# Kernel tuning notes

Measured on AMD Instinct MI355X. Metric: run time of the kernel, lower is better.

## Reference

```python
import jax
import jax.numpy as jnp
from jax import lax

D_MODEL = 2048
BATCH = 16
SEQ = 2048
DEPTH = 4

GRID_W = 64
CTX_LEN = 256
N_MIXERS = 2
N_RWKV = (DEPTH + N_MIXERS - 1) // N_MIXERS
N_MLSTM = DEPTH // N_MIXERS
N_DIRS = 2
NORM_EPS = 1e-6

RWKV_HEAD = 64
RWKV_HEADS = D_MODEL // RWKV_HEAD
DECAY_LORA = 96
ICLR_LORA = 96
VRES_LORA = 64
GATE_LORA = 256
RWKV_GN_EPS = RWKV_HEAD * 1e-5

MLSTM_HEADS = 8
MLSTM_DV = D_MODEL // MLSTM_HEADS
MLSTM_DK = MLSTM_DV // 2
MLSTM_QK = MLSTM_HEADS * MLSTM_DK
MLSTM_V = MLSTM_HEADS * MLSTM_DV
MLSTM_PROJ = 2 * MLSTM_QK + 2 * MLSTM_V + N_DIRS * 2 * MLSTM_HEADS
CHUNK = 64
GATE_CAP = 15.0

D_FF = ((8 * D_MODEL + 767) // 768) * 256


def _rmsnorm(x, g):
    x32 = x.astype(jnp.float32)
    y = x32 * lax.rsqrt(jnp.mean(x32 * x32, axis=-1, keepdims=True) + NORM_EPS)
    return (y * g.astype(jnp.float32)).astype(x.dtype)


def _head_layernorm(y, n_heads, eps):
    shp = y.shape
    y32 = y.astype(jnp.float32).reshape(shp[:-1] + (n_heads, shp[-1] // n_heads))
    mu = jnp.mean(y32, axis=-1, keepdims=True)
    var = jnp.mean(jnp.square(y32 - mu), axis=-1, keepdims=True)
    return ((y32 - mu) * lax.rsqrt(var + eps)).reshape(shp)


def _grid_shift(h):
    b, t, d = h.shape
    rows = t // GRID_W
    q = d // 4
    g = h.reshape(b, rows, GRID_W, d)
    left = jnp.pad(g[:, :, :-1, :q], ((0, 0), (0, 0), (1, 0), (0, 0)))
    right = jnp.pad(g[:, :, 1:, q:2 * q], ((0, 0), (0, 0), (0, 1), (0, 0)))
    up = jnp.pad(g[:, :-1, :, 2 * q:3 * q], ((0, 0), (1, 0), (0, 0), (0, 0)))
    down = jnp.pad(g[:, 1:, :, 3 * q:], ((0, 0), (0, 1), (0, 0), (0, 0)))
    return jnp.concatenate([left, right, up, down], axis=-1).reshape(b, t, d)


def _seq_shift(h):
    half = h.shape[-1] // 2
    prev = jnp.pad(h[:, :-1, :half], ((0, 0), (1, 0), (0, 0)))
    nxt = jnp.pad(h[:, 1:, half:], ((0, 0), (0, 1), (0, 0)))
    return jnp.concatenate([prev, nxt], axis=-1)


def _dwconv_grid(u, w, bias):
    b, t, ch = u.shape
    rows = t // GRID_W
    y = lax.conv_general_dilated(u.reshape(b, rows, GRID_W, ch), w[:, :, None, :].astype(u.dtype),
                                 (1, 1), 'SAME', dimension_numbers=('NHWC', 'HWIO', 'NHWC'),
                                 feature_group_count=ch)
    return y.reshape(b, t, ch) + bias


def _dwconv_seq(u, w, bias):
    ch = u.shape[-1]
    y = lax.conv_general_dilated(u, w[:, None, :].astype(u.dtype), (1,), 'SAME',
                                 dimension_numbers=('NWC', 'WIO', 'NWC'), feature_group_count=ch)
    return y + bias


def _to_dirs(c_fwd, x_fwd, c_bwd, x_bwd):
    fwd = jnp.concatenate([c_fwd, x_fwd], axis=1)
    bwd = jnp.concatenate([jnp.flip(c_bwd, 1), jnp.flip(x_bwd, 1)], axis=1)
    return jnp.stack([fwd, bwd], axis=0)


def _from_dirs(y, l):
    yf, yb = y[0], y[1]
    return (yf[:, :l] + jnp.flip(yb[:, :l], 1), yf[:, l:] + jnp.flip(yb[:, l:], 1))


def _swiglu(h, w_in, w_out):
    u = h @ w_in
    return (jax.nn.silu(u[..., :D_FF]) * u[..., D_FF:]) @ w_out


def _rwkv7_scan(r, decay, k, v, z, b):
    nz, nb, tt, nh, n = r.shape
    tfirst = lambda a: jnp.moveaxis(a, 2, 0).astype(jnp.float32)

    def step(s, inp):
        r_t, w_t, k_t, v_t, z_t, b_t = inp
        sz = jnp.einsum('zbhvk,zbhk->zbhv', s, z_t)
        s = s * w_t[..., None, :] + sz[..., :, None] * b_t[..., None, :] + v_t[..., :, None] * k_t[..., None, :]
        return s, jnp.einsum('zbhvk,zbhk->zbhv', s, r_t)

    s0 = jnp.zeros((nz, nb, nh, n, n), jnp.float32)
    _, y = lax.scan(step, s0, (tfirst(r), tfirst(decay), tfirst(k), tfirst(v), tfirst(z), tfirst(b)))
    return jnp.moveaxis(y, 0, 2)


def _rwkv7_project(h, xx, p, v_first):
    xr, xw, xk, xv, xa, xg = [h + xx * p['mu'][n] for n in range(6)]
    r = xr @ p['w_r']
    k = xk @ p['w_k']
    v = xv @ p['w_v']
    if v_first is not None:
        v = v + (v_first - v) * jax.nn.sigmoid(p['v0'] + (xv @ p['v1']) @ p['v2'])
    w_pre = p['w0'][:, None, None, :] + jnp.einsum(
        'zbtr,zrd->zbtd', jnp.tanh(jnp.einsum('btd,zdr->zbtr', xw, p['w1'])), p['w2'])
    decay = jnp.exp(-jnp.exp(-jax.nn.softplus(-w_pre.astype(jnp.float32)) - 0.5))
    a = jax.nn.sigmoid(p['a0'][:, None, None, :] + jnp.einsum(
        'zbtr,zrd->zbtd', jnp.einsum('btd,zdr->zbtr', xa, p['a1']), p['a2']))
    g = jax.nn.sigmoid(xg @ p['g1']) @ p['g2']
    kk = (k * p['k_k']).astype(jnp.float32).reshape(k.shape[:-1] + (RWKV_HEADS, RWKV_HEAD))
    kk = (kk / jnp.maximum(jnp.linalg.norm(kk, axis=-1, keepdims=True), 1e-12)).reshape(k.shape).astype(k.dtype)
    k_mod = k * (1 + (a - 1) * p['k_a'])
    return r, decay, k_mod, v, -kk, kk * a, g


def _rwkv7_mixer(hx, hc, p, v_first, need_ctx):
    nb, t, d = hx.shape
    l = hc.shape[1]
    vf_c, vf_x = (None, None) if v_first is None else v_first
    rx, dx, kx, vx, zx, bx, gx = _rwkv7_project(hx, _grid_shift(hx) - hx, p, vf_x)
    rc, dc, kc, vc, zc, bc, gc = _rwkv7_project(hc, _seq_shift(hc) - hc, p, vf_c)
    heads = lambda a: a.reshape(a.shape[:-1] + (RWKV_HEADS, RWKV_HEAD))
    shared = lambda u_c, u_x: heads(_to_dirs(u_c, u_x, u_c, u_x))
    split = lambda u_c, u_x: heads(_to_dirs(u_c[0], u_x[0], u_c[1], u_x[1]))
    y = _rwkv7_scan(shared(rc, rx), split(dc, dx), split(kc, kx), shared(vc, vx), shared(zc, zx), split(bc, bx))
    y_c, y_x = _from_dirs(y.reshape(N_DIRS, nb, l + t, d), l)

    def readout(y_s, r, k_mod, v, g):
        yn = _head_layernorm(y_s, RWKV_HEADS, RWKV_GN_EPS) * p['ln_w'] + p['ln_b']
        rk = heads(r[None] * k_mod * p['r_k'].reshape(-1)).sum(-1).sum(0)
        bonus = (rk[..., None] * heads(v)).reshape(v.shape)
        return ((yn + bonus) * g).astype(hx.dtype) @ p['w_o']

    out_x = readout(y_x, rx, kx, vx, gx)
    out_c = readout(y_c, rc, kc, vc, gc) if need_ctx else None
    return out_x, out_c, (vc, vx)


def _mlstm_chunkwise(q, k, v, ig, lf):
    nz, nb, tt, nh, dk = q.shape
    dv = v.shape[-1]
    nc = tt // CHUNK

    def chunks(a):
        a = a.astype(jnp.float32).reshape((nz, nb, nc, CHUNK, nh) + a.shape[4:])
        return jnp.swapaxes(jnp.moveaxis(a, 2, 0), 3, 4)

    causal = jnp.tril(jnp.ones((CHUNK, CHUNK), dtype=bool))

    def step(carry, inp):
        c_st, n_st, m_st = carry
        qc, kc, vc, ic, fc = inp
        bcum = jnp.cumsum(fc, axis=-1)
        log_d = jnp.where(causal, bcum[..., :, None] - bcum[..., None, :] + ic[..., None, :], -jnp.inf)
        log_inter = bcum + m_st[..., None]
        m_t = jnp.maximum(log_inter, jnp.max(log_d, axis=-1))
        s = jnp.einsum('zbhtd,zbhjd->zbhtj', qc, kc) * jnp.exp(log_d - m_t[..., None])
        w_inter = jnp.exp(log_inter - m_t)
        num = w_inter[..., None] * jnp.einsum('zbhtd,zbhde->zbhte', qc, c_st) + jnp.einsum('zbhtj,zbhje->zbhte', s, vc)
        den = w_inter * jnp.einsum('zbhtd,zbhd->zbht', qc, n_st) + jnp.sum(s, axis=-1)
        h_out = num / jnp.maximum(jnp.abs(den), jnp.exp(-m_t))[..., None]
        b_end = bcum[..., -1]
        a_j = b_end[..., None] - bcum + ic
        m_new = jnp.maximum(b_end + m_st, jnp.max(a_j, axis=-1))
        wk = jnp.exp(a_j - m_new[..., None])[..., None] * kc
        dec = jnp.exp(b_end + m_st - m_new)
        c_st = dec[..., None, None] * c_st + jnp.einsum('zbhjd,zbhje->zbhde', wk, vc)
        n_st = dec[..., None] * n_st + jnp.sum(wk, axis=-2)
        return (c_st, n_st, m_new), h_out

    init = (jnp.zeros((nz, nb, nh, dk, dv), jnp.float32), jnp.zeros((nz, nb, nh, dk), jnp.float32),
            jnp.zeros((nz, nb, nh), jnp.float32))
    _, hs = lax.scan(step, init, (chunks(q), chunks(k), chunks(v), chunks(ig), chunks(lf)))
    hs = jnp.moveaxis(jnp.swapaxes(hs, 3, 4), 0, 2)
    return hs.reshape(nz, nb, tt, nh, dv).astype(v.dtype)


def _mlstm_mixer(hx, hc, p, need_ctx):
    nb, t, d = hx.shape
    l = hc.shape[1]

    def project(h, conv):
        u = h @ p['w_in']
        qk = jax.nn.silu(conv(u[..., :2 * MLSTM_QK]))
        v = u[..., 2 * MLSTM_QK:2 * MLSTM_QK + MLSTM_V]
        o = u[..., 2 * MLSTM_QK + MLSTM_V:2 * MLSTM_QK + 2 * MLSTM_V]
        gates = u[..., 2 * MLSTM_QK + 2 * MLSTM_V:].reshape(u.shape[:-1] + (N_DIRS, 2, MLSTM_HEADS)) + p['b_gate']
        gates = GATE_CAP * jnp.tanh(gates.astype(jnp.float32) / GATE_CAP)
        q = qk[..., :MLSTM_QK] * (MLSTM_DK ** -0.5)
        k = qk[..., MLSTM_QK:]
        return q, k, v, o, gates[..., 0, :], jax.nn.log_sigmoid(gates[..., 1, :])

    qx, kx, vx, ox, ix, fx = project(hx, lambda a: _dwconv_grid(a, p['conv_w'], p['conv_b']))
    qc, kc, vc, oc, ic, fc = project(hc, lambda a: _dwconv_seq(a, p['conv_w'][1], p['conv_b']))
    hd = lambda a, dh: a.reshape(a.shape[:-1] + (MLSTM_HEADS, dh))
    q = hd(_to_dirs(qc, qx, qc, qx), MLSTM_DK)
    k = hd(_to_dirs(kc, kx, kc, kx), MLSTM_DK)
    v = hd(_to_dirs(vc, vx, vc, vx), MLSTM_DV)
    ig = _to_dirs(ic[:, :, 0], ix[:, :, 0], ic[:, :, 1], ix[:, :, 1])
    lf = _to_dirs(fc[:, :, 0], fx[:, :, 0], fc[:, :, 1], fx[:, :, 1])
    h = _mlstm_chunkwise(q, k, v, ig, lf).reshape(N_DIRS, nb, l + t, MLSTM_V)
    h_c, h_x = _from_dirs(h, l)

    def readout(h_s, o):
        hn = _head_layernorm(h_s, MLSTM_HEADS, NORM_EPS) * p['norm_w']
        return (hn * jax.nn.sigmoid(o.astype(jnp.float32))).astype(hx.dtype) @ p['w_out']

    out_x = readout(h_x, ox)
    out_c = readout(h_c, oc) if need_ctx else None
    return out_x, out_c


def setup_inputs(seed: int = 0) -> dict:
    key = jax.random.key(seed)
    ks = iter(jax.random.split(key, 64))
    d = D_MODEL
    na, nbl = N_RWKV, N_MLSTM
    nrm = lambda shape, scale: jax.random.normal(next(ks), shape, jnp.float32) * scale
    uni = lambda shape, lo, hi: jax.random.uniform(next(ks), shape, jnp.float32, lo, hi)
    b_gate = jnp.stack([nrm((nbl, N_DIRS, MLSTM_HEADS), 0.1),
                        uni((nbl, N_DIRS, MLSTM_HEADS), 3.0, 6.0)], axis=2)
    return {
        'x': nrm((BATCH, SEQ, d), 1.0),
        'c': nrm((BATCH, d), 1.0),
        'ctx': nrm((BATCH, CTX_LEN, d), 1.0),
        'c_ctx': nrm((d,), 1.0),
        'mod_w': nrm((DEPTH, d, 6 * d), 0.5 * d ** -0.5),
        'mod_b': nrm((DEPTH, 6 * d), 0.02),
        'norm_g': 1.0 + nrm((DEPTH, 2, d), 0.02),
        'final_g': 1.0 + nrm((d,), 0.02),
        'rwkv_mu': uni((na, 6, d), 0.0, 1.0),
        'rwkv_w_r': nrm((na, d, d), d ** -0.5),
        'rwkv_w_k': nrm((na, d, d), d ** -0.5),
        'rwkv_w_v': nrm((na, d, d), d ** -0.5),
        'rwkv_w_o': nrm((na, d, d), d ** -0.5),
        'rwkv_w0': uni((na, N_DIRS, d), -6.0, -0.5),
        'rwkv_w1': nrm((na, N_DIRS, d, DECAY_LORA), d ** -0.5),
        'rwkv_w2': nrm((na, N_DIRS, DECAY_LORA, d), 0.5 * DECAY_LORA ** -0.5),
        'rwkv_a0': nrm((na, N_DIRS, d), 0.3),
        'rwkv_a1': nrm((na, N_DIRS, d, ICLR_LORA), d ** -0.5),
        'rwkv_a2': nrm((na, N_DIRS, ICLR_LORA, d), 0.5 * ICLR_LORA ** -0.5),
        'rwkv_g1': nrm((na, d, GATE_LORA), d ** -0.5),
        'rwkv_g2': nrm((na, GATE_LORA, d), GATE_LORA ** -0.5),
        'rwkv_k_k': 0.85 + nrm((na, d), 0.02),
        'rwkv_k_a': 1.0 + nrm((na, d), 0.02),
        'rwkv_r_k': nrm((na, RWKV_HEADS, RWKV_HEAD), 0.1),
        'rwkv_ln_w': 1.0 + nrm((na, d), 0.02),
        'rwkv_ln_b': nrm((na, d), 0.02),
        'rwkv_v0': nrm((na - 1, d), 0.3),
        'rwkv_v1': nrm((na - 1, d, VRES_LORA), d ** -0.5),
        'rwkv_v2': nrm((na - 1, VRES_LORA, d), 0.5 * VRES_LORA ** -0.5),
        'mlstm_w_in': nrm((nbl, d, MLSTM_PROJ), d ** -0.5),
        'mlstm_b_gate': b_gate,
        'mlstm_conv_w': nrm((nbl, 3, 3, 2 * MLSTM_QK), 1.0 / 3.0),
        'mlstm_conv_b': nrm((nbl, 2 * MLSTM_QK), 0.02),
        'mlstm_norm_w': 1.0 + nrm((nbl, MLSTM_V), 0.02),
        'mlstm_w_out': nrm((nbl, MLSTM_V, d), MLSTM_V ** -0.5),
        'ffn_w_in': nrm((DEPTH, d, 2 * D_FF), d ** -0.5),
        'ffn_w_out': nrm((DEPTH, D_FF, d), D_FF ** -0.5),
    }


def reference(x, c, ctx, c_ctx, mod_w, mod_b, norm_g, final_g,
              rwkv_mu, rwkv_w_r, rwkv_w_k, rwkv_w_v, rwkv_w_o, rwkv_w0, rwkv_w1, rwkv_w2,
              rwkv_a0, rwkv_a1, rwkv_a2, rwkv_g1, rwkv_g2, rwkv_k_k, rwkv_k_a, rwkv_r_k,
              rwkv_ln_w, rwkv_ln_b, rwkv_v0, rwkv_v1, rwkv_v2,
              mlstm_w_in, mlstm_b_gate, mlstm_conv_w, mlstm_conv_b, mlstm_norm_w, mlstm_w_out,
              ffn_w_in, ffn_w_out):
    v_first = None
    for i in range(DEPTH):
        last = i == DEPTH - 1
        j = i // N_MIXERS
        mod_x = jax.nn.silu(c) @ mod_w[i] + mod_b[i]
        mod_c = jax.nn.silu(c_ctx) @ mod_w[i] + mod_b[i]
        sh1, sc1, gt1, sh2, sc2, gt2 = jnp.split(mod_x[:, None, :], 6, axis=-1)
        csh1, csc1, cgt1, csh2, csc2, cgt2 = jnp.split(mod_c, 6, axis=-1)
        hx = _rmsnorm(x, norm_g[i, 0]) * (1 + sc1) + sh1
        hc = _rmsnorm(ctx, norm_g[i, 0]) * (1 + csc1) + csh1
        if i % N_MIXERS == 0:
            p = {'mu': rwkv_mu[j], 'w_r': rwkv_w_r[j], 'w_k': rwkv_w_k[j], 'w_v': rwkv_w_v[j],
                 'w_o': rwkv_w_o[j], 'w0': rwkv_w0[j], 'w1': rwkv_w1[j], 'w2': rwkv_w2[j],
                 'a0': rwkv_a0[j], 'a1': rwkv_a1[j], 'a2': rwkv_a2[j], 'g1': rwkv_g1[j], 'g2': rwkv_g2[j],
                 'k_k': rwkv_k_k[j], 'k_a': rwkv_k_a[j], 'r_k': rwkv_r_k[j],
                 'ln_w': rwkv_ln_w[j], 'ln_b': rwkv_ln_b[j]}
            if j > 0:
                p['v0'] = rwkv_v0[j - 1]
                p['v1'] = rwkv_v1[j - 1]
                p['v2'] = rwkv_v2[j - 1]
            out_x, out_c, v_pair = _rwkv7_mixer(hx, hc, p, v_first if j > 0 else None, not last)
            if j == 0:
                v_first = v_pair
        else:
            p = {'w_in': mlstm_w_in[j], 'b_gate': mlstm_b_gate[j], 'conv_w': mlstm_conv_w[j],
                 'conv_b': mlstm_conv_b[j], 'norm_w': mlstm_norm_w[j], 'w_out': mlstm_w_out[j]}
            out_x, out_c = _mlstm_mixer(hx, hc, p, not last)
        x = x + gt1 * out_x
        hx = _rmsnorm(x, norm_g[i, 1]) * (1 + sc2) + sh2
        x = x + gt2 * _swiglu(hx, ffn_w_in[i], ffn_w_out[i])
        if not last:
            ctx = ctx + cgt1 * out_c
            hc = _rmsnorm(ctx, norm_g[i, 1]) * (1 + csc2) + csh2
            ctx = ctx + cgt2 * _swiglu(hc, ffn_w_in[i], ffn_w_out[i])
    return _rmsnorm(x, final_g)
```

## Files before the change

### kernel.hip

```cpp
#include <hip/hip_runtime.h>
#include <cstdio>
#include <cstdint>

#define LAS __attribute__((address_space(3)))
#define GAS __attribute__((address_space(1)))
typedef unsigned short bf16_t;
typedef short bf16x8 __attribute__((ext_vector_type(8)));
typedef short bf16x4 __attribute__((ext_vector_type(4)));
typedef float f32x4 __attribute__((ext_vector_type(4)));
typedef float f32x2 __attribute__((ext_vector_type(2)));
typedef unsigned u32x4 __attribute__((ext_vector_type(4)));
typedef unsigned u32x2 __attribute__((ext_vector_type(2)));
#define LDS_WAIT() asm volatile("s_waitcnt lgkmcnt(0)" ::: "memory")
#define VM_WAIT() asm volatile("s_waitcnt vmcnt(0)" ::: "memory")

constexpr int D = 2048, NB = 16, SEQ = 2048, CTXL = 256, SROW = 2304, T = NB * SROW;
constexpr int NGRP = 2, BG = 8, TG = BG * SROW;
constexpr int DFF = 5632;
constexpr int RH = 32;
constexpr int MH = 8, MDV = 256, MDK = 128, MPROJ = 6176, ULD = 6144;
constexpr int MODLD = 6 * D;
constexpr int NIN = 37;
enum { I_X = 0, I_C, I_CTX, I_CCTX, I_MODW, I_MODB, I_NORMG, I_FINALG, I_MU, I_WR, I_WK, I_WV, I_WO, I_W0, I_W1, I_W2, I_A0, I_A1, I_A2, I_G1, I_G2, I_KK, I_KA, I_RK, I_LNW, I_LNB,
       I_V0, I_V1, I_V2, I_MWIN, I_BGATE, I_CONVW, I_CONVB, I_MNORMW, I_MWOUT, I_FWIN, I_FWOUT };

constexpr size_t MiB = 1u << 20;
constexpr size_t WS_CTL = 0, CTL_ZERO_BYTES = 1 * MiB;
constexpr size_t WS_MOD = 1 * MiB;
constexpr size_t WS_XRES = 5 * MiB;
constexpr size_t WS_VF = 293 * MiB;
constexpr size_t WS_WMIX = 437 * MiB;
constexpr size_t WS_WFFN = 479 * MiB;
constexpr size_t WS_ACT = 545 * MiB;
constexpr size_t WS_END = WS_ACT + 977 * MiB;
static_assert(WS_END <= (size_t)1536 * MiB, "ws");
constexpr size_t WM_R = 0, WM_K = 8 * MiB, WM_V = 16 * MiB, WM_O = 24 * MiB, WM_W1 = 32 * MiB, WM_A1 = 33 * MiB, WM_G1 = 34 * MiB, WM_V1 = 35 * MiB,
                 WM_W2 = 36 * MiB, WM_A2 = 38 * MiB, WM_G2 = 40 * MiB, WM_V2 = 41 * MiB;
constexpr size_t WM_MIN = 0, WM_MOUT = 25 * MiB;
constexpr size_t WF_IN = 0, WF_OUT = 44 * MiB;
constexpr size_t SLOT = 72 * MiB;
constexpr size_t AR_MIX = 0;
constexpr size_t AR_H = 432 * MiB;
constexpr size_t AR_R = 432 * MiB, AR_K = 504 * MiB, AR_V = 576 * MiB;
constexpr size_t AR_LORA = 648 * MiB;
constexpr size_t AR_Y = 684 * MiB;
constexpr size_t AR_RK = 828 * MiB;
constexpr size_t AR_AO = 833 * MiB;
constexpr size_t AM_HB = 0, AM_U = 144 * MiB, AM_QK = 576 * MiB, AM_HZ1 = 720 * MiB, AM_G = 864 * MiB;
constexpr size_t AF_H2 = 0, AF_U = 144 * MiB;

constexpr int LDS_BYTES = 147456;
constexpr int LDSCTL_OFF = LDS_BYTES - 256;

__device__ __forceinline__ float bf2f(bf16_t b) { return __uint_as_float(((unsigned)b) << 16); }
typedef __bf16 bf16x2n_t __attribute__((ext_vector_type(2)));
__device__ __forceinline__ unsigned pk2(float lo, float hi) { const f32x2 v = {lo, hi}; return __builtin_bit_cast(unsigned, __builtin_convertvector(v, bf16x2n_t)); }
__device__ __forceinline__ unsigned f2bf(float f) { return pk2(f, f) & 0xffffu; }
__device__ __forceinline__ unsigned pk2a(float lo, float hi) { unsigned r; asm("v_cvt_pk_bf16_f32 %0, %1, %2" : "=v"(r) : "v"(lo), "v"(hi)); return r; }
__device__ __forceinline__ unsigned f2bfa(float f) { return pk2a(f, f) & 0xffffu; }
__device__ __forceinline__ float lo_bf(unsigned w) { return __uint_as_float(w << 16); }
__device__ __forceinline__ float hi_bf(unsigned w) { return __uint_as_float(w & 0xffff0000u); }
__device__ __forceinline__ float sigmoidf_(float x) { return __builtin_amdgcn_rcpf(1.0f + __expf(-x)); }
__device__ __forceinline__ float tanhf_(float x) { return 1.0f - 2.0f * __builtin_amdgcn_rcpf(1.0f + __expf(2.0f * x)); }
__device__ __forceinline__ float siluf_(float x) { return x * __builtin_amdgcn_rcpf(1.0f + __expf(-x)); }
template <int CTRL> __device__ __forceinline__ float dpp_(float v) { return __int_as_float(__builtin_amdgcn_update_dpp(0, __float_as_int(v), CTRL, 0xF, 0xF, true)); }
__device__ __forceinline__ float rl_(float v, int k) { return __int_as_float(__builtin_amdgcn_readlane(__float_as_int(v), k)); }
__device__ __forceinline__ float sum8_(float v) { v += dpp_<0xB1>(v); v += dpp_<0x4E>(v); v += dpp_<0x141>(v); return v; }
__device__ __forceinline__ float sum16_(float v) { v = sum8_(v); v += dpp_<0x140>(v); return v; }
__device__ __forceinline__ float wave_sum_dpp(float v) { v = sum16_(v); return (rl_(v, 0) + rl_(v, 16)) + (rl_(v, 32) + rl_(v, 48)); }
__device__ __forceinline__ float wave_sum(float v) { return wave_sum_dpp(v); }
__device__ __forceinline__ float shfl_xor_(float v, int mask, int lane) { return __int_as_float(__builtin_amdgcn_ds_bpermute((lane ^ mask) << 2, __float_as_int(v))); }

#define XB_TMO      128
#define XB_XCNT(j)  (256  + 64 * (j))
#define XB_XSUB(j)  (1280 + 64 * (j))
#define XB_XGEN(j)  (2304 + 64 * (j))
#define XB_TOP      3328
#define XB_TOPGEN   3392
#define XCD_BAR_WORDS 3456
#define XB_SPIN_CAP (1u << 24)

__device__ __forceinline__ unsigned xb_ld(unsigned* p)              { return __hip_atomic_load(p, __ATOMIC_RELAXED, __HIP_MEMORY_SCOPE_AGENT); }
__device__ __forceinline__ unsigned xb_add(unsigned* p, unsigned v) { return __hip_atomic_fetch_add(p, v, __ATOMIC_RELAXED, __HIP_MEMORY_SCOPE_AGENT); }
__device__ __forceinline__ unsigned xb_xcc_id() { return (unsigned)__builtin_amdgcn_s_getreg((3 << 11) | 20) & 0xFu; }
#define XB_SPIN(cond, bar) do { unsigned _sp = 0; while (cond) { __builtin_amdgcn_s_sleep(1); \
    if ((++_sp & 255u) == 0u) { if (xb_ld(&(bar)[XB_TMO])) break; if (_sp > XB_SPIN_CAP) { atomicAdd(&(bar)[XB_TMO], 1u); break; } } } } while (0)

struct XcdBarrier { unsigned* bar; unsigned x; volatile LAS unsigned* st; };

__device__ __forceinline__ XcdBarrier xcd_barrier_post(unsigned* bar, volatile LAS unsigned* st) {
    XcdBarrier b; b.bar = bar; b.x = xb_xcc_id(); b.st = st;
    if (threadIdx.x == 0) (void)xb_add(&bar[XB_XCNT(b.x)], 1u);
    return b;
}
__device__ __forceinline__ void xcd_barrier_complete(unsigned* bar, unsigned x, unsigned& nloc, unsigned& nx) {
    const unsigned G = gridDim.x * gridDim.y * gridDim.z;
    unsigned sum, cnt, mine, sp = 0u;
    for (;;) {
        sum = 0u; cnt = 0u; mine = 0u;
#pragma unroll
        for (unsigned j = 0; j < 16; ++j) { const unsigned c = xb_ld(&bar[XB_XCNT(j)]); sum += c; cnt += (c > 0u) ? 1u : 0u; mine = (j == x) ? c : mine; }
        if (sum == G) break;
        __builtin_amdgcn_s_sleep(1);
        if ((++sp & 255u) == 0u) { if (xb_ld(&bar[XB_TMO])) break; if (sp > XB_SPIN_CAP) { atomicAdd(&bar[XB_TMO], 1u); break; } }
    }
    nloc = mine > 0u ? mine : 1u; nx = cnt > 0u ? cnt : 1u;
}
__device__ __forceinline__ void xcd_barrier(const XcdBarrier& b) {
    asm volatile("s_waitcnt vmcnt(0)" ::: "memory");
    __syncthreads();
    if (threadIdx.x == 0) {
        unsigned* bar = b.bar;
        __builtin_amdgcn_s_waitcnt(0);
        unsigned nloc = b.st[0], nx = b.st[1];
        if (nloc == 0u) { xcd_barrier_complete(bar, b.x, nloc, nx); b.st[0] = nloc; b.st[1] = nx; }
        const unsigned old = xb_add(&bar[XB_XSUB(b.x)], 1u);
        const unsigned gen = old / nloc;
        if (old + 1u == (gen + 1u) * nloc) {
            __builtin_amdgcn_fence(__ATOMIC_RELEASE, "agent");
            asm volatile("s_waitcnt vmcnt(0)" ::: "memory");
            const unsigned og = xb_add(&bar[XB_TOP], 1u);
            const unsigned tg = og / nx;
            if (og + 1u == (tg + 1u) * nx) xb_add(&bar[XB_TOPGEN], 1u);
            else XB_SPIN(xb_ld(&bar[XB_TOPGEN]) == tg, bar);
            __builtin_amdgcn_fence(__ATOMIC_ACQUIRE, "agent");
            xb_add(&bar[XB_XGEN(b.x)], 1u);
            asm volatile("s_waitcnt vmcnt(0)" ::: "memory");
        } else {
            XB_SPIN(xb_ld(&bar[XB_XGEN(b.x)]) == gen, bar);
            __builtin_amdgcn_fence(__ATOMIC_ACQUIRE, "agent");
            asm volatile("s_waitcnt vmcnt(0)" ::: "memory");
        }
    }
    __syncthreads();
}
#ifndef GP_ALIGN
#define GP_ALIGN true
#endif
#ifndef GP_SP2
#define GP_SP2 true
#endif
namespace pg8 {
constexpr int BM = 256, BK = 64, HALF = 128, HTB = HALF * BK * 2  , STAGE_BYTES = 8 * HTB, NXCD = 8, WGM = 8;

__host__ __device__ __forceinline__ int lds_byte(int r, int c) { const int st = (r >> 4) * 2 + (c >> 5), rr = r & 15, cc = c & 31, ob = rr * 64 + cc * 2; return st * 1024 + (ob ^ (((ob >> 9) & 1) << 5)); }
__host__ __device__ __forceinline__ void stage_rc(int b, int& R, int& C) { const int st = b / 1024, sb = b % 1024, swz = sb ^ (((sb >> 9) & 1) << 5); R = (st >> 1) * 16 + swz / 64; C = (st & 1) * 32 + (swz % 64) / 2; }
__host__ __device__ __forceinline__ int perm32(int rho) { const int n = rho >> 4, i = rho & 15; return 8 * (i >> 2) + 4 * n + (i & 3); }

struct Unit { int pm, pn; };
struct Gemm { const bf16_t* A; const bf16_t* Bt; int M, N, K; };

struct StaticOrder {
    int nM, nN, nwg, G, c, skip;
    __host__ __device__ void init(int M, int N, int G_, int c_, int skip_ = 0) { nM = M / BM; nN = N / BM; nwg = nM * nN; G = G_; c = c_; skip = skip_; }
    __host__ __device__ bool next(int i, Unit& u) const {
        const long L = (long)i * G + c; if (L >= nwg) return false;
        int wgid = (int)L; { const int q = nwg / NXCD, r = nwg % NXCD, xcd = wgid % NXCD, off = wgid / NXCD; wgid = (xcd < r ? xcd * (q + 1) : r * (q + 1) + (xcd - r) * q) + off; }
        const int nig = WGM * nN, gid = wgid / nig, fm = gid * WGM, gsz = (nM - fm) < WGM ? (nM - fm) : WGM;
        u.pm = fm + ((wgid % nig) % gsz); u.pn = (wgid % nig) / gsz; if (skip) u.pm += (u.pm >> 3) + 1; return true;
    }
    __device__ __forceinline__ void a_ready(const Unit&) const {}
    __device__ __forceinline__ void done(const Unit&) const {}
};
__device__ __forceinline__ unsigned cvt_pk_bf16(float lo, float hi) { unsigned r; asm volatile("v_cvt_pk_bf16_f32 %0, %1, %2" : "=v"(r) : "v"(lo), "v"(hi)); return r; }
template <class Epi, class Sched, bool ALIGN_EPI = false, bool SP2 = false>
__device__ __forceinline__ void gemm_phase(LAS unsigned char* lds, const Gemm g, const Sched& S, const Epi& E) {
    int tid_ = threadIdx.x; asm volatile("" : "+v"(tid_));
    const int tid = tid_, wid = __builtin_amdgcn_readfirstlane(tid >> 6), lane = tid & 63, wr = wid >> 2, wc = wid & 3, fr = lane & 15, fq = lane >> 4;
    const int K = g.K, nt = K / BK;
    unsigned voffA[2], voffB[2];
#pragma unroll
    for (int i = 0; i < 2; ++i) { int R, C; stage_rc(tid * 16 + i * 8192, R, C); const int Rb = E.perm() ? ((R & ~31) + perm32(R & 31)) : R;
        voffA[i] = (unsigned)(R * K + C) * 2u; voffB[i] = (unsigned)(Rb * K + C) * 2u; }
    const size_t kstep = (size_t)(BK * 2);
    const size_t hstep = (size_t)HALF * K * 2;
    const size_t tstep = 2 * hstep;
    const unsigned ldsw = (unsigned)wid * 1024u;
    const int aoff = lds_byte(wr * 64 + fr, fq * 8), boff = lds_byte(wc * 32 + fr, fq * 8);
#define PG8_SA(b, h) (((b) * 2 + (h)) * HTB)
#define PG8_SB(b, h) ((4 + (b) * 2 + (h)) * HTB)
#define PG8_STAGE(bufoff, gbase, voff) do { _Pragma("unroll") for (int _i = 0; _i < 2; ++_i) \
        __builtin_amdgcn_global_load_lds((const unsigned*)((const char*)(gbase) + (voff)[_i]), (LAS unsigned*)(lds + (bufoff) + ldsw + _i * 8192), 16, 0, 0); } while (0)
#define PG8_LDA(dst, b, h) do { _Pragma("unroll") for (int m = 0; m < 4; ++m) _Pragma("unroll") for (int k = 0; k < 2; ++k) dst[m][k] = *(const LAS bf16x8*)(lds + PG8_SA(b, h) + aoff + m * 2048 + k * 1024); } while (0)
#define PG8_LDB(dst, b, h) do { _Pragma("unroll") for (int n = 0; n < 2; ++n) _Pragma("unroll") for (int k = 0; k < 2; ++k) dst[n][k] = *(const LAS bf16x8*)(lds + PG8_SB(b, h) + boff + n * 2048 + k * 1024); } while (0)
#define PG8_MMA(ai, bj, At, Bt) do { __builtin_amdgcn_s_setprio(1); _Pragma("unroll") for (int m = 0; m < 4; ++m) _Pragma("unroll") for (int n = 0; n < 2; ++n) _Pragma("unroll") for (int k = 0; k < 2; ++k) \
        acc[ai][bj][m][n] = __builtin_amdgcn_mfma_f32_16x16x32_bf16(Bt[n][k], At[m][k], acc[ai][bj][m][n], 0, 0, 0); __builtin_amdgcn_s_setprio(0); } while (0)
#define PG8_WAIT_V(n) asm volatile("s_waitcnt vmcnt(" #n ")" ::: "memory")
#define PG8_WAIT_L(n) asm volatile("s_waitcnt lgkmcnt(" #n ")" ::: "memory")
#define PG8_BAR __builtin_amdgcn_s_barrier()
#define PG8_SCHED __builtin_amdgcn_sched_barrier(0)
    Unit cur, nxt; int ui = 0;
    if (!S.next(0, cur)) return;
    f32x4 acc[2][2][4][2];
#pragma unroll
    for (int a = 0; a < 2; ++a)
#pragma unroll
        for (int b = 0; b < 2; ++b)
#pragma unroll
            for (int m = 0; m < 4; ++m)
#pragma unroll
                for (int n = 0; n < 2; ++n) acc[a][b][m][n] = (f32x4){0.f, 0.f, 0.f, 0.f};
    bf16x8 At[4][2], B0[2][2], B1[2][2];
    const char* cA = (const char*)g.A + (size_t)cur.pm * tstep; const char* cB = (const char*)g.Bt + (size_t)cur.pn * tstep;
    S.a_ready(cur);
    if constexpr (SP2) {
        PG8_STAGE(PG8_SB(0, 0), cB, voffB); PG8_STAGE(PG8_SB(0, 1), cB + hstep, voffB); PG8_STAGE(PG8_SA(0, 0), cA, voffA); PG8_STAGE(PG8_SA(0, 1), cA + hstep, voffA);
        if (wr == 1) PG8_BAR;
        PG8_WAIT_V(2); PG8_BAR;
        PG8_STAGE(PG8_SB(1, 0), cB + kstep, voffB); PG8_STAGE(PG8_SA(1, 0), cA + kstep, voffA); PG8_STAGE(PG8_SB(1, 1), cB + hstep + kstep, voffB);
        PG8_WAIT_V(6); PG8_BAR;
    } else {
        PG8_STAGE(PG8_SB(0, 0), cB, voffB); PG8_STAGE(PG8_SA(0, 0), cA, voffA); PG8_STAGE(PG8_SB(0, 1), cB + hstep, voffB); PG8_STAGE(PG8_SA(0, 1), cA + hstep, voffA);
        if (wr == 1) PG8_BAR;
        PG8_WAIT_V(4); PG8_BAR;
        PG8_STAGE(PG8_SB(1, 0), cB + kstep, voffB); PG8_STAGE(PG8_SA(1, 0), cA + kstep, voffA); PG8_STAGE(PG8_SB(1, 1), cB + hstep + kstep, voffB);
        PG8_WAIT_V(6); PG8_BAR;
    }
    for (;;) {
        const bool has_next = S.next(ui + 1, nxt);
        const char* nA = has_next ? (const char*)g.A + (size_t)nxt.pm * tstep : cA; const char* nB = has_next ? (const char*)g.Bt + (size_t)nxt.pn * tstep : cB;
#pragma unroll 1
        for (int t = 0; t < nt; t += 2) {
            const bool last = (t == nt - 2);
            const char* a1 = cA + (size_t)(t + 1) * kstep;
            const char* a2 = last ? nA : cA + (size_t)(t + 2) * kstep; const char* b2 = last ? nB : cB + (size_t)(t + 2) * kstep;
            const char* a3 = a2 + kstep; const char* b3 = b2 + kstep;
            if (last && has_next) S.a_ready(nxt);
            if constexpr (SP2) {
            PG8_LDB(B0, 0, 0); PG8_LDB(B1, 0, 1); PG8_SCHED; PG8_LDA(At, 0, 0); PG8_STAGE(PG8_SA(1, 1), a1 + hstep, voffA);
            PG8_WAIT_V(8); PG8_WAIT_L(0); PG8_BAR; PG8_MMA(0, 0, At, B0); PG8_MMA(0, 1, At, B1); PG8_BAR; PG8_SCHED;
            PG8_LDA(At, 0, 1); PG8_STAGE(PG8_SB(0, 0), b2, voffB); PG8_STAGE(PG8_SB(0, 1), b2 + hstep, voffB); PG8_STAGE(PG8_SA(0, 0), a2, voffA);
            PG8_WAIT_V(8); PG8_WAIT_L(0); PG8_BAR; PG8_MMA(1, 0, At, B0); PG8_MMA(1, 1, At, B1); PG8_BAR; PG8_SCHED;
            PG8_LDB(B0, 1, 0); PG8_LDB(B1, 1, 1); PG8_SCHED; PG8_LDA(At, 1, 0); PG8_STAGE(PG8_SA(0, 1), a2 + hstep, voffA);
            PG8_WAIT_V(8); PG8_WAIT_L(0); PG8_BAR; PG8_MMA(0, 0, At, B0); PG8_MMA(0, 1, At, B1); PG8_BAR; PG8_SCHED;
            PG8_LDA(At, 1, 1); PG8_STAGE(PG8_SB(1, 0), b3, voffB); PG8_STAGE(PG8_SB(1, 1), b3 + hstep, voffB); PG8_STAGE(PG8_SA(1, 0), a3, voffA);
            PG8_WAIT_V(8); PG8_WAIT_L(0); PG8_BAR; PG8_MMA(1, 0, At, B0); PG8_MMA(1, 1, At, B1); PG8_BAR; PG8_SCHED;
            } else {
            PG8_LDB(B0, 0, 0); PG8_SCHED; PG8_LDA(At, 0, 0); PG8_STAGE(PG8_SA(1, 1), a1 + hstep, voffA);
            PG8_WAIT_L(8); PG8_BAR; PG8_WAIT_L(0); PG8_MMA(0, 0, At, B0); PG8_BAR; PG8_SCHED;
            PG8_LDB(B1, 0, 1); PG8_STAGE(PG8_SB(0, 0), b2, voffB);
            PG8_BAR; PG8_WAIT_L(0); PG8_MMA(0, 1, At, B1); PG8_BAR;
            PG8_LDA(At, 0, 1); PG8_STAGE(PG8_SA(0, 0), a2, voffA);
            PG8_BAR; PG8_WAIT_L(0); PG8_MMA(1, 0, At, B0); PG8_BAR; PG8_SCHED;
            PG8_STAGE(PG8_SB(0, 1), b2 + hstep, voffB);
            PG8_WAIT_V(6); PG8_BAR; PG8_MMA(1, 1, At, B1); PG8_BAR;
            PG8_LDB(B0, 1, 0); PG8_SCHED; PG8_LDA(At, 1, 0); PG8_STAGE(PG8_SA(0, 1), a2 + hstep, voffA);
            PG8_WAIT_L(8); PG8_BAR; PG8_WAIT_L(0); PG8_MMA(0, 0, At, B0); PG8_BAR; PG8_SCHED;
            PG8_LDB(B1, 1, 1); PG8_STAGE(PG8_SB(1, 0), b3, voffB);
            PG8_BAR; PG8_WAIT_L(0); PG8_MMA(0, 1, At, B1); PG8_BAR;
            PG8_LDA(At, 1, 1); PG8_STAGE(PG8_SA(1, 0), a3, voffA);
            PG8_BAR; PG8_WAIT_L(0); PG8_MMA(1, 0, At, B0); PG8_BAR; PG8_SCHED;
            PG8_STAGE(PG8_SB(1, 1), b3 + hstep, voffB);
            PG8_WAIT_V(6); PG8_BAR; PG8_MMA(1, 1, At, B1); PG8_BAR;
            }
        }
        if constexpr (ALIGN_EPI) { if (wr == 0) PG8_BAR; }
        if constexpr (!Epi::AFTER_DRAIN) { int wr_ = wr, wc_ = wc, fr_ = fr, fq_ = fq; asm volatile("" : "+s"(wr_), "+s"(wc_), "+v"(fr_), "+v"(fq_));
            E(acc, cur, wr_, wc_, fr_, fq_); S.done(cur); }
        if (!has_next) break;
#pragma unroll
        for (int a = 0; a < 2; ++a)
#pragma unroll
            for (int b = 0; b < 2; ++b)
#pragma unroll
                for (int m = 0; m < 4; ++m)
#pragma unroll
                    for (int n = 0; n < 2; ++n) acc[a][b][m][n] = (f32x4){0.f, 0.f, 0.f, 0.f};
        cur = nxt; cA = nA; cB = nB; ++ui;
        if constexpr (ALIGN_EPI) { if (wr == 1) PG8_BAR; }
    }
    PG8_WAIT_V(0);
    if constexpr (!ALIGN_EPI) { if (wr == 0) PG8_BAR; }
    PG8_BAR;
    if constexpr (Epi::AFTER_DRAIN) { E.fused(acc, cur, wr, wc, fr, fq, lds, wid, lane); S.done(cur); }
#undef PG8_SA
#undef PG8_SB
#undef PG8_STAGE
#undef PG8_LDA
#undef PG8_LDB
#undef PG8_MMA
#undef PG8_WAIT_V
#undef PG8_WAIT_L
#undef PG8_BAR
#undef PG8_SCHED
}
}
namespace pg8 {
typedef const f32x4 (&AccRef)[2][2][4][2];

struct EpiStore {
    static constexpr bool PERM = true, AFTER_DRAIN = false; __device__ __forceinline__ bool perm() const { return true; }
    bf16_t* O; int ldc; int act; int split_cols; size_t split_stride; int gate_pn; float* G; const float* bgate;
    __device__ __forceinline__ void operator()(AccRef acc, const Unit& u, int wr, int wc, int fr, int fq) const {
        const int row0 = u.pm * BM + wr * 64 + fr;
        if (u.pn == gate_pn) {
            if (wc == 0) {
#pragma unroll
                for (int n = 0; n < 2; ++n) {
                    const int c0 = 8 * fq + 4 * n;
                    const f32x4 bg = *(const f32x4*)(bgate + c0);
                    const bool isf = (c0 & 8) != 0;
#pragma unroll
                    for (int ai = 0; ai < 2; ++ai)
#pragma unroll
                        for (int m = 0; m < 4; ++m) {
                            f32x4 v = acc[ai][0][m][n] + bg, o;
#pragma unroll
                            for (int j = 0; j < 4; ++j) { const float cpd = 15.0f * tanhf_(v[j] * (1.0f / 15.0f)); const float eu = __expf(-cpd); o[j] = isf ? -(eu < 9.765625e-4f ? eu - 0.5f * eu * eu : __logf(1.0f + eu)) : cpd; }
                            *(f32x4*)(G + (size_t)(row0 + ai * HALF + m * 16) * 32 + c0) = o;
                        }
                }
            }
            return;
        }
        int colt = u.pn * BM; bf16_t* base = O;
        if (split_cols) { const int t = colt / split_cols; base += (size_t)t * split_stride; colt -= t * split_cols; }
        const int col0 = colt + wc * 32 + 8 * fq;
#pragma unroll
        for (int ai = 0; ai < 2; ++ai)
#pragma unroll
            for (int m = 0; m < 4; ++m) { bf16_t* rowp = base + (size_t)(row0 + ai * HALF + m * 16) * ldc + col0;
#pragma unroll
                for (int bj = 0; bj < 2; ++bj) { f32x4 v0 = acc[ai][bj][m][0], v1 = acc[ai][bj][m][1];
                    if (act == 1) {
#pragma unroll
                        for (int j = 0; j < 4; ++j) { v0[j] = tanhf_(v0[j]); v1[j] = tanhf_(v1[j]); } }
                    else if (act == 2) {
#pragma unroll
                        for (int j = 0; j < 4; ++j) { v0[j] = sigmoidf_(v0[j]); v1[j] = sigmoidf_(v1[j]); } }
                    u32x4 w; w.x = cvt_pk_bf16(v0[0], v0[1]); w.y = cvt_pk_bf16(v0[2], v0[3]); w.z = cvt_pk_bf16(v1[0], v1[1]); w.w = cvt_pk_bf16(v1[2], v1[3]);
                    *(u32x4*)(rowp + bj * HALF) = w; } }
    }
};

struct EpiSigAff {
    static constexpr bool PERM = true, AFTER_DRAIN = false; __device__ __forceinline__ bool perm() const { return true; }
    bf16_t* O; size_t split_stride; const float* bias; float scale;
    __device__ __forceinline__ void operator()(AccRef acc, const Unit& u, int wr, int wc, int fr, int fq) const {
        const int row0 = u.pm * BM + wr * 64 + fr;
        int colt = u.pn * BM; const int t = colt / D; bf16_t* base = O + (size_t)t * split_stride; colt -= t * D;
        const int col0 = colt + wc * 32 + 8 * fq, bcol0 = u.pn * BM + wc * 32 + 8 * fq;
        f32x4 bv[2][2];
#pragma unroll
        for (int bj = 0; bj < 2; ++bj)
#pragma unroll
            for (int n = 0; n < 2; ++n) bv[bj][n] = *(const f32x4*)(bias + bcol0 + bj * HALF + 4 * n);
#pragma unroll
        for (int ai = 0; ai < 2; ++ai)
#pragma unroll
            for (int m = 0; m < 4; ++m) { bf16_t* rowp = base + (size_t)(row0 + ai * HALF + m * 16) * D + col0;
#pragma unroll
                for (int bj = 0; bj < 2; ++bj) { f32x4 v0 = acc[ai][bj][m][0] + bv[bj][0], v1 = acc[ai][bj][m][1] + bv[bj][1];
#pragma unroll
                    for (int j = 0; j < 4; ++j) { v0[j] = scale * sigmoidf_(v0[j]); v1[j] = scale * sigmoidf_(v1[j]); }
                    u32x4 w; w.x = cvt_pk_bf16(v0[0], v0[1]); w.y = cvt_pk_bf16(v0[2], v0[3]); w.z = cvt_pk_bf16(v1[0], v1[1]); w.w = cvt_pk_bf16(v1[2], v1[3]);
                    *(u32x4*)(rowp + bj * HALF) = w; } }
    }
};

struct EpiVmix {
    static constexpr bool PERM = true, AFTER_DRAIN = false; __device__ __forceinline__ bool perm() const { return true; }
    bf16_t* V; const bf16_t* VF; const float* v0;
    __device__ __forceinline__ void operator()(AccRef acc, const Unit& u, int wr, int wc, int fr, int fq) const {
        const int row0 = u.pm * BM + wr * 64 + fr; const int col0 = u.pn * BM + wc * 32 + 8 * fq;
        f32x4 bv[2][2];
#pragma unroll
        for (int bj = 0; bj < 2; ++bj)
#pragma unroll
            for (int n = 0; n < 2; ++n) bv[bj][n] = *(const f32x4*)(v0 + col0 + bj * HALF + 4 * n);
#pragma unroll
        for (int ai = 0; ai < 2; ++ai) {
            u32x4 vvs[4][2], ffs[4][2];
#pragma unroll
            for (int m = 0; m < 4; ++m) { const size_t off = (size_t)(row0 + ai * HALF + m * 16) * D + col0;
#pragma unroll
                for (int bj = 0; bj < 2; ++bj) { vvs[m][bj] = *(const u32x4*)(V + off + bj * HALF); ffs[m][bj] = *(const u32x4*)(VF + off + bj * HALF); } }
            asm volatile("" ::: "memory");
#pragma unroll
            for (int m = 0; m < 4; ++m) { const size_t off = (size_t)(row0 + ai * HALF + m * 16) * D + col0;
#pragma unroll
                for (int bj = 0; bj < 2; ++bj) {
                    const u32x4 vv = vvs[m][bj], ff = ffs[m][bj];
                    const f32x4 a0 = acc[ai][bj][m][0] + bv[bj][0], a1 = acc[ai][bj][m][1] + bv[bj][1];
                    float o[8];
#pragma unroll
                    for (int j = 0; j < 4; ++j) {
                        const unsigned vw = j == 0 ? vv.x : j == 1 ? vv.y : j == 2 ? vv.z : vv.w, fw = j == 0 ? ff.x : j == 1 ? ff.y : j == 2 ? ff.z : ff.w;
                        const float s0 = sigmoidf_(j < 2 ? a0[2 * j] : a1[2 * j - 4]), s1 = sigmoidf_(j < 2 ? a0[2 * j + 1] : a1[2 * j - 3]);
                        const float x0 = lo_bf(vw), x1 = hi_bf(vw), f0 = lo_bf(fw), f1 = hi_bf(fw);
                        o[2 * j] = x0 + (f0 - x0) * s0; o[2 * j + 1] = x1 + (f1 - x1) * s1; }
                    u32x4 w; w.x = cvt_pk_bf16(o[0], o[1]); w.y = cvt_pk_bf16(o[2], o[3]); w.z = cvt_pk_bf16(o[4], o[5]); w.w = cvt_pk_bf16(o[6], o[7]);
                    *(u32x4*)(V + off + bj * HALF) = w; } }
            asm volatile("" ::: "memory"); }
    }
};

struct EpiResid {
    static constexpr bool PERM = false, AFTER_DRAIN = false; __device__ __forceinline__ bool perm() const { return false; }
    float* X; const float* gate; int tile0; const float* srcx; const float* srcc;
    __device__ __forceinline__ void operator()(AccRef acc, const Unit& u, int wr, int wc, int fr, int fq) const {
        const int gpm = tile0 + u.pm; const int b = gpm / 9, tix = gpm % 9; const int idx = (tix == 0) ? 16 : b;
        const int rloc = wr * 64 + fr, col0 = u.pn * BM + wc * 32 + 4 * fq;
        const float* src = srcx ? (tix == 0 ? srcc + (size_t)b * CTXL * D : srcx + ((size_t)b * SEQ + (size_t)(tix - 1) * BM) * D) : X + (size_t)gpm * BM * D;
        float* dst = X + (size_t)gpm * BM * D;
        f32x4 gv[2][2];
#pragma unroll
        for (int bj = 0; bj < 2; ++bj)
#pragma unroll
            for (int n = 0; n < 2; ++n) gv[bj][n] = *(const f32x4*)(gate + (size_t)idx * MODLD + col0 + bj * HALF + n * 16);
        f32x4 (&ac)[2][2][4][2] = const_cast<f32x4 (&)[2][2][4][2]>(acc);
        f32x4 xa[2][2], xb[2][2];
#define RES_LD(dstv, ai_, m_) do { const size_t off_ = (size_t)(rloc + (ai_) * HALF + (m_) * 16) * D + col0; _Pragma("unroll") for (int bj = 0; bj < 2; ++bj) _Pragma("unroll") for (int n = 0; n < 2; ++n) \
            dstv[bj][n] = *(const f32x4*)(src + off_ + bj * HALF + n * 16); } while (0)
#define RES_FMA(srcv, ai_, m_) do { _Pragma("unroll") for (int bj = 0; bj < 2; ++bj) _Pragma("unroll") for (int n = 0; n < 2; ++n) ac[ai_][bj][m_][n] = srcv[bj][n] + gv[bj][n] * ac[ai_][bj][m_][n]; } while (0)
#define RES_F asm volatile("" ::: "memory")
        RES_LD(xa, 0, 0); RES_LD(xb, 0, 1); RES_F;
        RES_FMA(xa, 0, 0); RES_LD(xa, 0, 2); RES_F; RES_FMA(xb, 0, 1); RES_LD(xb, 0, 3); RES_F;
        RES_FMA(xa, 0, 2); RES_LD(xa, 1, 0); RES_F; RES_FMA(xb, 0, 3); RES_LD(xb, 1, 1); RES_F;
        RES_FMA(xa, 1, 0); RES_LD(xa, 1, 2); RES_F; RES_FMA(xb, 1, 1); RES_LD(xb, 1, 3); RES_F;
        RES_FMA(xa, 1, 2); RES_FMA(xb, 1, 3);
#undef RES_F
#undef RES_LD
#undef RES_FMA
        asm volatile("" ::: "memory");
#pragma unroll
        for (int ai = 0; ai < 2; ++ai)
#pragma unroll
            for (int m = 0; m < 4; ++m) { const size_t off = (size_t)(rloc + ai * HALF + m * 16) * D + col0;
#pragma unroll
                for (int bj = 0; bj < 2; ++bj)
#pragma unroll
                    for (int n = 0; n < 2; ++n) *(f32x4*)(dst + off + bj * HALF + n * 16) = ac[ai][bj][m][n]; }
    }
};

struct EpiSwiglu {
    static constexpr bool PERM = true, AFTER_DRAIN = false; __device__ __forceinline__ bool perm() const { return true; }
    bf16_t* O;
    __device__ __forceinline__ void operator()(AccRef acc, const Unit& u, int wr, int wc, int fr, int fq) const {
        const int row0 = u.pm * BM + wr * 64 + fr; const int col0 = u.pn * HALF + wc * 32 + 8 * fq;
#pragma unroll
        for (int ai = 0; ai < 2; ++ai)
#pragma unroll
            for (int m = 0; m < 4; ++m) { bf16_t* rowp = O + (size_t)(row0 + ai * HALF + m * 16) * DFF + col0;
                f32x4 v0, v1;
#pragma unroll
                for (int j = 0; j < 4; ++j) { v0[j] = siluf_(acc[ai][0][m][0][j]) * acc[ai][1][m][0][j]; v1[j] = siluf_(acc[ai][0][m][1][j]) * acc[ai][1][m][1][j]; }
                u32x4 w; w.x = cvt_pk_bf16(v0[0], v0[1]); w.y = cvt_pk_bf16(v0[2], v0[3]); w.z = cvt_pk_bf16(v1[0], v1[1]); w.w = cvt_pk_bf16(v1[2], v1[3]);
                *(u32x4*)rowp = w; }
    }
};
struct EpiAny {
    static constexpr bool AFTER_DRAIN = false;
    int kind;
    void* p0; const void* p1; const void* p2; const void* p3; int i0, i1, i2; size_t s0; float f0;
    __device__ __forceinline__ bool perm() const { return kind != 3; }
    __device__ __forceinline__ void operator()(AccRef acc, const Unit& u, int wr, int wc, int fr, int fq) const {
        switch (kind) {
        case 0: { EpiStore e{(bf16_t*)p0, i0, i1, 0, 0, i2, (float*)const_cast<void*>(p1), (const float*)p2}; e(acc, u, wr, wc, fr, fq); break; }
        case 1: { EpiSigAff e{(bf16_t*)p0, s0, (const float*)p1, f0}; e(acc, u, wr, wc, fr, fq); break; }
        case 2: { EpiVmix e{(bf16_t*)p0, (const bf16_t*)p1, (const float*)p2}; e(acc, u, wr, wc, fr, fq); break; }
        case 3: { EpiResid e{(float*)p0, (const float*)p1, 0, (const float*)p2, (const float*)p3}; e(acc, u, wr, wc, fr, fq); break; }
        default: { EpiSwiglu e{(bf16_t*)p0}; e(acc, u, wr, wc, fr, fq); break; }
        }
    }
};
}

template <class Epi>
__device__ __forceinline__ void run_gemm_t(LAS unsigned char* lds, const pg8::Gemm& g, const pg8::StaticOrder& S, const Epi& E) { pg8::gemm_phase<Epi, pg8::StaticOrder, GP_ALIGN, GP_SP2>(lds, g, S, E); }
__device__ __forceinline__ void run_gemm(LAS unsigned char* lds, const bf16_t* A, const bf16_t* Bt, int M, int N, int K, int skip, const pg8::EpiAny& E, int& urot) {
    pg8::Gemm g{A, Bt, M, N, K};
    const int G = (int)gridDim.x; const int Meff = skip ? (M / 9) * 8 : M; const int nwg = (Meff / 256) * (N / 256);
    const int c = ((int)blockIdx.x + G - (urot % G)) % G;
    pg8::StaticOrder S; S.init(Meff, N, G, c, skip);
    switch (E.kind) {
    case 0: { pg8::EpiStore e{(bf16_t*)E.p0, E.i0, E.i1, 0, 0, E.i2, (float*)const_cast<void*>(E.p1), (const float*)E.p2}; run_gemm_t(lds, g, S, e); break; }
    case 1: { pg8::EpiSigAff e{(bf16_t*)E.p0, E.s0, (const float*)E.p1, E.f0}; run_gemm_t(lds, g, S, e); break; }
    case 2: { pg8::EpiVmix e{(bf16_t*)E.p0, (const bf16_t*)E.p1, (const float*)E.p2}; run_gemm_t(lds, g, S, e); break; }
    case 3: { pg8::EpiResid e{(float*)E.p0, (const float*)E.p1, 0, (const float*)E.p2, (const float*)E.p3}; run_gemm_t(lds, g, S, e); break; }
    default: { pg8::EpiSwiglu e{(bf16_t*)E.p0}; run_gemm_t(lds, g, S, e); break; }
    }
    urot += nwg;
}
struct Args { const float* in[NIN]; float* out; unsigned char* ws; int ph_lo, ph_hi; };
static_assert(sizeof(Args) == NIN * 8 + 8 + 8 + 8, "Args has no padding");

typedef const __attribute__((address_space(4))) Args* CArgs;
__device__ __forceinline__ CArgs opaque_args() { CArgs p = (CArgs)__builtin_amdgcn_kernarg_segment_ptr(); asm volatile("" : "+s"(p)); return p; }
struct Tc { LAS unsigned char* lds; int tid, lane, wave, bid, G, gw, ngw; };
__device__ __forceinline__ Tc mk_tc(LAS unsigned char* lds) { Tc t; int tid = threadIdx.x; asm volatile("" : "+v"(tid)); t.lds = lds; t.tid = tid; t.lane = tid & 63; t.wave = __builtin_amdgcn_readfirstlane(tid >> 6);
    t.bid = blockIdx.x; t.G = gridDim.x; t.gw = t.bid * 8 + t.wave; t.ngw = t.G * 8; return t; }

template <class RM>
__device__ __forceinline__ void tr_item(const float* W, int ldw, bf16_t* WT, int ldk, const RM& rm, LAS float* scr, int kb, int nb, int lane) {
    const int k0 = 64 * kb, n0 = 32 * nb;
    float tmp[32];
#pragma unroll
    for (int i = 0; i < 32; ++i) { const int kk = 2 * i + (lane >> 5); tmp[i] = W[(size_t)(k0 + kk) * ldw + n0 + (lane & 31)]; }
    asm volatile("" ::: "memory");
#pragma unroll
    for (int i = 0; i < 32; ++i) { const int kk = 2 * i + (lane >> 5); scr[kk * 33 + (lane & 31)] = tmp[i]; }
    LDS_WAIT();
    const int c = lane & 7;
#pragma unroll
    for (int j = 0; j < 4; ++j) { const int n = (lane >> 3) + 8 * j; const LAS float* s = scr + (8 * c) * 33 + n;
        u32x4 o; o.x = pk2(s[0 * 33], s[1 * 33]); o.y = pk2(s[2 * 33], s[3 * 33]); o.z = pk2(s[4 * 33], s[5 * 33]); o.w = pk2(s[6 * 33], s[7 * 33]);
        *(u32x4*)(WT + (size_t)rm(n0 + n) * ldk + k0 + 8 * c) = o; }
    LDS_WAIT();
}
struct RmId { __device__ __forceinline__ int operator()(int n) const { return n; } };
struct RmSwiglu { __device__ __forceinline__ int operator()(int n) const { const int up = n >= DFF ? 1 : 0; const int m = n - up * DFF; return 256 * (m >> 7) + 128 * up + (m & 127); } };

template <class RM>
__device__ __forceinline__ void tr_matrix(const Tc& t, const float* W, int K, int N, int ldw, bf16_t* WT, int ldk, const RM& rm) {
    LAS float* scr = (LAS float*)(t.lds + t.wave * 16384);
    const int nkb = K / 64, nnb = N / 32, items = nkb * nnb;
    for (int it = t.gw; it < items; it += t.ngw) tr_item(W, ldw, WT, ldk, rm, scr, it / nnb, it % nnb, t.lane);
}
template <class SRC>
__device__ __forceinline__ void build_small(const Tc& t, bf16_t* dst, int NR, int KC, const SRC& src) {
    const int total = NR * (KC / 8);
    for (int i = t.gw * 64 + t.lane; i < total; i += t.ngw * 64) { const int n = i % NR, ko = i / NR;
        float v[8];
#pragma unroll
        for (int j = 0; j < 8; ++j) v[j] = src(n, 8 * ko + j);
        u32x4 o; o.x = pk2(v[0], v[1]); o.y = pk2(v[2], v[3]); o.z = pk2(v[4], v[5]); o.w = pk2(v[6], v[7]);
        *(u32x4*)(dst + (size_t)n * KC + 8 * ko) = o; }
}

__device__ __forceinline__ void convert_rwkv(const Tc& t, CArgs a, int jl) {
    bf16_t* wm = (bf16_t*)(a->ws + WS_WMIX);
    const size_t dd = (size_t)D * D;
    tr_matrix(t, a->in[I_WR] + jl * dd, D, D, D, (bf16_t*)((char*)wm + WM_R), D, RmId());
    tr_matrix(t, a->in[I_WK] + jl * dd, D, D, D, (bf16_t*)((char*)wm + WM_K), D, RmId());
    tr_matrix(t, a->in[I_WV] + jl * dd, D, D, D, (bf16_t*)((char*)wm + WM_V), D, RmId());
    tr_matrix(t, a->in[I_WO] + jl * dd, D, D, D, (bf16_t*)((char*)wm + WM_O), D, RmId());
    { const float* w1 = a->in[I_W1] + (size_t)jl * 2 * D * 96;
      build_small(t, (bf16_t*)((char*)wm + WM_W1), 256, D, [=](int n, int k) -> float { if (n >= 192) return 0.f; const int z = n >= 96 ? 1 : 0, r = n - 96 * z; return w1[((size_t)z * D + k) * 96 + r]; }); }
    { const float* a1 = a->in[I_A1] + (size_t)jl * 2 * D * 96;
      build_small(t, (bf16_t*)((char*)wm + WM_A1), 256, D, [=](int n, int k) -> float { if (n >= 192) return 0.f; const int z = n >= 96 ? 1 : 0, r = n - 96 * z; return a1[((size_t)z * D + k) * 96 + r]; }); }
    { const float* g1 = a->in[I_G1] + (size_t)jl * D * 256;
      build_small(t, (bf16_t*)((char*)wm + WM_G1), 256, D, [=](int n, int k) -> float { return g1[(size_t)k * 256 + n]; }); }
    if (jl > 0) { const float* v1 = a->in[I_V1] + (size_t)(jl - 1) * D * 64;
      build_small(t, (bf16_t*)((char*)wm + WM_V1), 256, D, [=](int n, int k) -> float { return n < 64 ? v1[(size_t)k * 64 + n] : 0.f; }); }
    { const float* w2 = a->in[I_W2] + (size_t)jl * 2 * 96 * D;
      build_small(t, (bf16_t*)((char*)wm + WM_W2), 2 * D, 256, [=](int n, int k) -> float { const int z = n >= D ? 1 : 0, ch = n - z * D, kk = k - 96 * z; return (kk >= 0 && kk < 96) ? w2[((size_t)z * 96 + kk) * D + ch] : 0.f; }); }
    { const float* a2 = a->in[I_A2] + (size_t)jl * 2 * 96 * D;
      build_small(t, (bf16_t*)((char*)wm + WM_A2), 2 * D, 256, [=](int n, int k) -> float { const int z = n >= D ? 1 : 0, ch = n - z * D, kk = k - 96 * z; return (kk >= 0 && kk < 96) ? a2[((size_t)z * 96 + kk) * D + ch] : 0.f; }); }
    { const float* g2 = a->in[I_G2] + (size_t)jl * 256 * D;
      build_small(t, (bf16_t*)((char*)wm + WM_G2), D, 256, [=](int n, int k) -> float { return g2[(size_t)k * D + n]; }); }
    if (jl > 0) { const float* v2 = a->in[I_V2] + (size_t)(jl - 1) * 64 * D;
      build_small(t, (bf16_t*)((char*)wm + WM_V2), D, 256, [=](int n, int k) -> float { return k < 64 ? v2[(size_t)k * D + n] : 0.f; }); }
}
__device__ __forceinline__ void convert_mlstm(const Tc& t, CArgs a, int jl) {
    bf16_t* win = (bf16_t*)(a->ws + WS_WMIX + WM_MIN); bf16_t* wout = (bf16_t*)(a->ws + WS_WMIX + WM_MOUT);
    tr_matrix(t, a->in[I_MWIN] + (size_t)jl * D * MPROJ, D, MPROJ, MPROJ, win, D, RmId());
    { u32x4* z = (u32x4*)(win + (size_t)MPROJ * D); const int total = (6400 - MPROJ) * D / 8; unsigned zz = 0u; asm volatile("" : "+v"(zz)); const u32x4 zero = {zz, zz, zz, zz};
      for (int i = t.gw * 64 + t.lane; i < total; i += t.ngw * 64) z[i] = zero; }
    tr_matrix(t, a->in[I_MWOUT] + (size_t)jl * D * D, D, D, D, wout, D, RmId());
}
__device__ __forceinline__ void convert_ffn_in(const Tc& t, CArgs a, int layer) {
    tr_matrix(t, a->in[I_FWIN] + (size_t)layer * D * 2 * DFF, D, 2 * DFF, 2 * DFF, (bf16_t*)(a->ws + WS_WFFN + WF_IN), D, RmSwiglu());
}
__device__ __forceinline__ void convert_ffn_out(const Tc& t, CArgs a, int layer) {
    tr_matrix(t, a->in[I_FWOUT] + (size_t)layer * DFF * D, DFF, D, D, (bf16_t*)(a->ws + WS_WFFN + WF_OUT), DFF, RmId());
}
__device__ __forceinline__ bool tail_crew(const Tc& t, int urot0, int nwg, Tc& ts) {
    const int G = t.G, r = nwg % G, c = (t.bid + G - (urot0 % G)) % G;
    ts = t;
    if (r == 0) return true;
    if (c < r) return false;
    ts.bid = c - r; ts.G = G - r; ts.gw = ts.bid * 8 + t.wave; ts.ngw = ts.G * 8; return true;
}

__device__ __forceinline__ void ph_prologue(const Tc& t, CArgs a) {
    LAS float* S = (LAS float*)t.lds;
    { f32x4 cv[17];
#pragma unroll
      for (int b = 0; b < 17; ++b) cv[b] = *(const f32x4*)((b < 16 ? a->in[I_C] + (size_t)b * D : a->in[I_CCTX]) + 4 * t.tid);
      const int k = 4 * t.tid;
#pragma unroll
      for (int b = 0; b < 17; ++b) { const f32x4 s = {siluf_(cv[b][0]), siluf_(cv[b][1]), siluf_(cv[b][2]), siluf_(cv[b][3])};
          *(LAS f32x4*)(S + b * 2056 + (k >> 10) * 1028 + (k & 1023)) = s; } }
    __syncthreads();
    float* mod = (float*)(a->ws + WS_MOD);
    const int col = t.lane & 31, kh = t.lane >> 5;
    for (int it = t.wave * t.G + t.bid; it < 4 * 384; it += t.ngw) { const int layer = it / 384, n0 = 32 * (it % 384);
        const auto wrs = __builtin_amdgcn_make_buffer_rsrc((void*)(a->in[I_MODW] + (size_t)layer * D * MODLD), (short)0, (int)((size_t)D * MODLD * 4), 0x00020000);
        const unsigned voff = (unsigned)(kh * 1024 * MODLD + n0 + col) * 4u;
        const LAS float* Sk = S + kh * 1028;
        f32x2 acc[17];
#pragma unroll
        for (int b = 0; b < 17; ++b) acc[b] = (f32x2){0.f, 0.f};
        float wa[8], wb[8];
#define MOD_LD(dst, k0_) do { _Pragma("unroll") for (int j = 0; j < 8; ++j) dst[j] = __builtin_bit_cast(float, __builtin_amdgcn_raw_buffer_load_b32(wrs, voff, (unsigned)(((k0_) + j) * MODLD * 4), 0)); } while (0)
#define MOD_FMA(src, k0_) do { _Pragma("unroll") for (int j4 = 0; j4 < 2; ++j4) { _Pragma("unroll") for (int b = 0; b < 17; ++b) { const f32x4 s = *(const LAS f32x4*)(Sk + b * 2056 + (k0_) + 4 * j4); \
            acc[b] = acc[b] + (f32x2){s[0], s[1]} * (f32x2){src[4 * j4], src[4 * j4 + 1]} + (f32x2){s[2], s[3]} * (f32x2){src[4 * j4 + 2], src[4 * j4 + 3]}; } asm volatile("" ::: "memory"); } } while (0)
        MOD_LD(wa, 0);
#pragma unroll 1
        for (int k0 = 0; k0 < 1024; k0 += 16) {
            MOD_LD(wb, k0 + 8);
            MOD_FMA(wa, k0);
            if (k0 + 16 < 1024) MOD_LD(wa, k0 + 16);
            MOD_FMA(wb, k0 + 8); }
#undef MOD_LD
#undef MOD_FMA
#pragma unroll
        for (int b = 0; b < 17; ++b) { float v = acc[b].x + acc[b].y; v += shfl_xor_(v, 32, t.lane);
            if (kh == 0) mod[((size_t)layer * 17 + b) * MODLD + n0 + col] = v + a->in[I_MODB][layer * MODLD + n0 + col]; } }
    __syncthreads();
}

template <bool OUT_BF16>
__device__ __forceinline__ void norm_rows(const Tc& t, CArgs a, int layer, int which, int row_begin, int nrows, void* out, bool from_inputs = false) {
    const float* xres = (const float*)(a->ws + WS_XRES);
    const float* mod = (const float*)(a->ws + WS_MOD) + (size_t)layer * 17 * MODLD;
    const int npw = (nrows + t.ngw - 1) / t.ngw;
    f32x4 gg[8], gm[8], sh[8];
    { const f32x4* gp = (const f32x4*)(a->in[I_NORMG] + (size_t)(layer * 2 + which) * D) + t.lane;
#pragma unroll
      for (int j = 0; j < 8; ++j) gg[j] = gp[64 * j]; }
    int cur_idx = -1;
    auto rowptr = [&](int r) -> const f32x4* { const int grow = row_begin + r; const int gb = grow / SROW, gs = grow % SROW;
        const float* rp = from_inputs ? (gs < CTXL ? a->in[I_CTX] + ((size_t)gb * CTXL + gs) * D : a->in[I_X] + ((size_t)gb * SEQ + (gs - CTXL)) * D) : xres + (size_t)grow * D;
        return (const f32x4*)rp + t.lane; };
    const int rfirst = t.gw * npw;
    if (rfirst >= nrows) return;
    const int nmine = (nrows - rfirst) < npw ? (nrows - rfirst) : npw;
    f32x4 xn[8];
    { const f32x4* xr = rowptr(rfirst);
#pragma unroll
      for (int j = 0; j < 8; ++j) xn[j] = xr[64 * j]; }
    for (int i = 0; i < nmine; ++i) { const int r = rfirst + i; const int grow = row_begin + r; const int idx = (grow % SROW) < CTXL ? 16 : grow / SROW;
        f32x4 v[8];
#pragma unroll
        for (int j = 0; j < 8; ++j) v[j] = xn[j];
        if (idx != cur_idx) { cur_idx = idx;
            const f32x4* shp = (const f32x4*)(mod + (size_t)idx * MODLD + (3 * which) * D) + t.lane; const f32x4* scp = (const f32x4*)(mod + (size_t)idx * MODLD + (3 * which + 1) * D) + t.lane;
#pragma unroll
            for (int j = 0; j < 8; ++j) { sh[j] = shp[64 * j]; gm[j] = gg[j] * (scp[64 * j] + 1.0f); } }
        if (i + 1 < nmine) { const f32x4* xr = rowptr(r + 1);
#pragma unroll
            for (int j = 0; j < 8; ++j) xn[j] = xr[64 * j]; }
        asm volatile("" ::: "memory");
        float ss = 0.f;
#pragma unroll
        for (int j = 0; j < 8; ++j) ss += (v[j].x * v[j].x + v[j].y * v[j].y) + (v[j].z * v[j].z + v[j].w * v[j].w);
        const float rstd = rsqrtf(wave_sum_dpp(ss) * (1.0f / D) + 1e-6f);
#pragma unroll
        for (int j = 0; j < 8; ++j) { const f32x4 o = v[j] * rstd * gm[j] + sh[j];
            if (OUT_BF16) { u32x2 w; w.x = pk2(o.x, o.y); w.y = pk2(o.z, o.w); ((u32x2*)((bf16_t*)out + (size_t)r * D))[64 * j + t.lane] = w; }
            else ((f32x4*)((float*)out + (size_t)r * D))[64 * j + t.lane] = o; }
        asm volatile("" ::: "memory");
    }
}

__device__ __forceinline__ void r2_mix(const Tc& t, CArgs a, int jl) {
    const bf16_t* H = (const bf16_t*)(a->ws + WS_ACT + AR_H);
    const int sl = t.gw & 3, c0 = 512 * sl + 8 * t.lane;
    const float* mu = a->in[I_MU] + (size_t)jl * 6 * D + c0;
    f32x4 m0[6], m1[6];
#pragma unroll
    for (int m = 0; m < 6; ++m) { m0[m] = *(const f32x4*)(mu + m * D); m1[m] = *(const f32x4*)(mu + m * D + 4); }
    const int rstep = t.ngw >> 2;
    for (int r0 = t.gw >> 2; r0 < TG; r0 += 4 * rstep) {
        u32x4 hw[4], nw[4];
#pragma unroll
        for (int k = 0; k < 4; ++k) { const int r = r0 + k * rstep; hw[k] = (u32x4){0u, 0u, 0u, 0u}; nw[k] = hw[k];
            if (r < TG) { const int s = r % SROW; int nr;
                if (s < CTXL) nr = sl < 2 ? (s > 0 ? r - 1 : -1) : (s < CTXL - 1 ? r + 1 : -1);
                else { const int i = s - CTXL, gr = i >> 6, gc = i & 63; nr = sl == 0 ? (gc > 0 ? r - 1 : -1) : sl == 1 ? (gc < 63 ? r + 1 : -1) : sl == 2 ? (gr > 0 ? r - 64 : -1) : (gr < 31 ? r + 64 : -1); }
                hw[k] = *(const u32x4*)(H + (size_t)r * D + c0);
                if (nr >= 0) nw[k] = *(const u32x4*)(H + (size_t)nr * D + c0); } }
        asm volatile("" ::: "memory");
#pragma unroll
        for (int k = 0; k < 4; ++k) { const int r = r0 + k * rstep;
            if (r < TG) {
                const f32x4 h0 = {lo_bf(hw[k].x), hi_bf(hw[k].x), lo_bf(hw[k].y), hi_bf(hw[k].y)}, h1 = {lo_bf(hw[k].z), hi_bf(hw[k].z), lo_bf(hw[k].w), hi_bf(hw[k].w)};
                const f32x4 n0 = {lo_bf(nw[k].x), hi_bf(nw[k].x), lo_bf(nw[k].y), hi_bf(nw[k].y)}, n1 = {lo_bf(nw[k].z), hi_bf(nw[k].z), lo_bf(nw[k].w), hi_bf(nw[k].w)};
                const f32x4 x0 = n0 - h0, x1 = n1 - h1;
#pragma unroll
                for (int m = 0; m < 6; ++m) { const f32x4 o0 = h0 + x0 * m0[m], o1 = h1 + x1 * m1[m];
                    u32x4 w; w.x = pk2(o0.x, o0.y); w.y = pk2(o0.z, o0.w); w.z = pk2(o1.x, o1.y); w.w = pk2(o1.z, o1.w);
                    *(u32x4*)(a->ws + WS_ACT + AR_MIX + (size_t)m * SLOT + ((size_t)r * D + c0) * 2) = w; } } }
        asm volatile("" ::: "memory");
    }
}

constexpr int R5_L = 16;
constexpr int R5_ZR = 0, R5_BK = 4608, R5_BKT = 9216, R5_V = 14336, R5_GL = 18432, R5_CH = 18688;
constexpr int R5_BUF = 2 * R5_CH;
constexpr int R5_GR = 2 * R5_BUF;
constexpr int R5_GRCH = 3072;
constexpr int R5_DS = R5_GR + 2 * R5_GRCH;
constexpr int R5_YS = R5_DS + 8 * 1024;
constexpr int R5_PW = R5_YS + 2 * 2 * 4096;
constexpr int R5_END = R5_PW + 8 * 4096;
static_assert(R5_END <= LDSCTL_OFF, "scan LDS");
__device__ __forceinline__ int r5_seq(int z, int tt) { return z == 0 ? tt : (tt < CTXL ? CTXL - 1 - tt : SROW + CTXL - 1 - tt); }

__device__ __forceinline__ void r5_scan(const Tc& t, CArgs a, int jl, int layer, int g) {
    const bf16_t* R = (const bf16_t*)(a->ws + WS_ACT + AR_R);
    const bf16_t* Kb = (const bf16_t*)(a->ws + WS_ACT + AR_K);
    const bf16_t* Vb = (layer == 0) ? (const bf16_t*)(a->ws + WS_VF) + (size_t)g * TG * D : (const bf16_t*)(a->ws + WS_ACT + AR_V);
    const int w = t.wave, lane = t.lane, c2 = w >> 2, q = w & 3, l15 = lane & 15, q4 = lane >> 4;
    for (int pair = t.bid; pair < BG * RH; pair += t.G) {
        const int z = pair / (BG * RH / 2), bl = (pair / (RH / 2)) % BG, h = 2 * (pair % (RH / 2)) + c2;
        const bf16_t* E = (const bf16_t*)(a->ws + WS_ACT + AR_MIX + (size_t)z * SLOT);
        const bf16_t* Aa = (const bf16_t*)(a->ws + WS_ACT + AR_MIX + (size_t)(2 + z) * SLOT);
        bf16_t* Y = (bf16_t*)(a->ws + WS_ACT + AR_Y + (size_t)z * SLOT);
        float* RKo = (float*)(a->ws + WS_ACT + AR_RK) + (size_t)z * TG * 32;
        const size_t colb = (size_t)h * 64 + lane;
        f32x4 ST[4];
#pragma unroll
        for (int cb = 0; cb < 4; ++cb) ST[cb] = (f32x4){0.f, 0.f, 0.f, 0.f};
        const int pst = q == 0 ? 0 : 6 * (q - 1), npass = q == 0 ? 0 : (q == 3 ? 2 : 3), plast = pst + 2 * npass;
        const int fst = q == 1 ? 0 : q == 2 ? 4 : 8, fcn = q == 0 ? 0 : (q == 3 ? 8 : 4);
        const int hf = lane >> 5, pi = lane & 31;
        unsigned pe[16], pr[3], pk[3], pv[3], pa[3];
        const int sd = z == 0 ? 1 : -1;
        const bf16_t* Eh = E + (size_t)bl * SROW * D + (size_t)h * 64; const bf16_t* Rh = R + (size_t)bl * SROW * D + (size_t)h * 64; const bf16_t* Kh = Kb + (size_t)bl * SROW * D + (size_t)h * 64;
        const bf16_t* Vh = Vb + (size_t)bl * SROW * D + (size_t)h * 64; const bf16_t* Ah = Aa + (size_t)bl * SROW * D + (size_t)h * 64;
        LAS f32x2* PW = (LAS f32x2*)(t.lds + R5_PW + w * 4096);
        f32x2 kkc2, kac2, rkc2;
        { const size_t c0 = (size_t)jl * D + (size_t)h * 64 + 2 * pi; kkc2 = *(const f32x2*)(a->in[I_KK] + c0); kac2 = *(const f32x2*)(a->in[I_KA] + c0); rkc2 = *(const f32x2*)(a->in[I_RK] + c0); }
        auto prep_load = [&](int n) {
            if (q == 0) return;
            const int s0 = r5_seq(z, n * R5_L); const unsigned rlo = (unsigned)(sd > 0 ? s0 : s0 - 15) * (unsigned)D;
#pragma unroll
            for (int i = 0; i < 16; ++i) if (i < plast) pe[i] = *(const unsigned*)(Eh + rlo + (unsigned)((sd > 0 ? i : 15 - i) * D) + 2u * (unsigned)pi);
#pragma unroll
            for (int ps = 0; ps < 3; ++ps) if (ps < npass) { const int st = pst + 2 * ps + hf; const unsigned off = rlo + (unsigned)((sd > 0 ? st : 15 - st) * D) + 2u * (unsigned)pi;
                pr[ps] = *(const unsigned*)(Rh + off); pk[ps] = *(const unsigned*)(Kh + off); pv[ps] = *(const unsigned*)(Vh + off); pa[ps] = *(const unsigned*)(Ah + off); }
        };
        auto halfsum = [&](float v) -> float { v = sum16_(v); const float h0 = rl_(v, 0) + rl_(v, 16), h1 = rl_(v, 32) + rl_(v, 48); return hf ? h1 : h0; };
        auto prep_finish = [&](int n) {
            if (q == 0) return;
            LAS unsigned char* cbuf = t.lds + (n & 1) * R5_BUF + c2 * R5_CH;
            LAS bf16_t* ZR = (LAS bf16_t*)(cbuf + R5_ZR); LAS bf16_t* BK = (LAS bf16_t*)(cbuf + R5_BK); LAS bf16_t* BKT = (LAS bf16_t*)(cbuf + R5_BKT);
            LAS float* Vs = (LAS float*)(cbuf + R5_V); LAS float* GL = (LAS float*)(cbuf + R5_GL);
            f32x2 lg = {0.f, 0.f};
#pragma unroll
            for (int i = 0; i < 16; ++i) if (i < plast) { lg = lg + (f32x2){lo_bf(pe[i]), hi_bf(pe[i])}; PW[i * 32 + pi] = lg; }
            if (q == 3 && hf == 0) *(LAS f32x2*)(GL + 2 * pi) = (f32x2){__expf(lg.x), __expf(lg.y)};
            asm volatile("s_waitcnt lgkmcnt(0)" ::: "memory");
            const int s0 = r5_seq(z, n * R5_L); float rkv[3] = {0.f, 0.f, 0.f};
#pragma unroll
            for (int ps = 0; ps < 3; ++ps) if (ps < npass) { const int st = pst + 2 * ps + hf;
                const f32x2 lgs = PW[st * 32 + pi]; f32x2 lgp = {0.f, 0.f}; if (st > 0) lgp = PW[(st - 1) * 32 + pi];
                const f32x2 r2 = {lo_bf(pr[ps]), hi_bf(pr[ps])}, k2 = {lo_bf(pk[ps]), hi_bf(pk[ps])}, v2 = {lo_bf(pv[ps]), hi_bf(pv[ps])}, a2 = {lo_bf(pa[ps]), hi_bf(pa[ps])};
                f32x2 kk2 = k2 * kkc2; const float n2 = halfsum(kk2.x * kk2.x + kk2.y * kk2.y); kk2 = kk2 * __builtin_amdgcn_rsqf(fmaxf(n2, 1e-24f));
                const f32x2 km2 = k2 * ((a2 - 1.0f) * kac2 + 1.0f);
                const f32x2 rkm = r2 * km2 * rkc2; const float rk = halfsum(rkm.x + rkm.y);
                rkv[ps] = rk;
                const f32x2 gi = {__expf(-lgs.x), __expf(-lgs.y)}, gt = {__expf(lgs.x), __expf(lgs.y)}, gp = {__expf(lgp.x), __expf(lgp.y)};
                const f32x2 zt = kk2 * gp * -1.0f, rt = r2 * gt, bt = kk2 * a2 * gi, kt = km2 * gi;
                const unsigned zw = pk2(zt.x, zt.y), rw = pk2(rt.x, rt.y), bw = pk2(bt.x, bt.y), kw = pk2(kt.x, kt.y);
                *(LAS unsigned*)(ZR + st * 72 + 2 * pi) = zw; *(LAS unsigned*)(ZR + (16 + st) * 72 + 2 * pi) = rw; *(LAS unsigned*)(BK + st * 72 + 2 * pi) = bw; *(LAS unsigned*)(BK + (16 + st) * 72 + 2 * pi) = kw;
                BKT[(2 * pi) * 40 + st] = (bf16_t)(bw & 0xffffu); BKT[(2 * pi + 1) * 40 + st] = (bf16_t)(bw >> 16);
                BKT[(2 * pi) * 40 + 16 + st] = (bf16_t)(kw & 0xffffu); BKT[(2 * pi + 1) * 40 + 16 + st] = (bf16_t)(kw >> 16);
                *(LAS f32x2*)(Vs + st * 64 + 2 * pi) = v2; }
            if (pi == 0) {
#pragma unroll
                for (int ps = 0; ps < 3; ++ps) if (ps < npass) RKo[((size_t)bl * SROW + s0 + sd * (pst + 2 * ps + hf)) * 32 + h] = rkv[ps]; }
        };
        constexpr int NCH = SROW / R5_L;
        prep_load(0); prep_finish(0); prep_load(1);
        __syncthreads();
        for (int n = 0; n < NCH; ++n) {
            LAS unsigned char* cbuf = t.lds + (n & 1) * R5_BUF + c2 * R5_CH;
            const LAS bf16_t* ZR = (const LAS bf16_t*)(cbuf + R5_ZR); const LAS bf16_t* BK = (const LAS bf16_t*)(cbuf + R5_BK); const LAS bf16_t* BKT = (const LAS bf16_t*)(cbuf + R5_BKT);
            const LAS float* Vs = (const LAS float*)(cbuf + R5_V); const LAS float* GL = (const LAS float*)(cbuf + R5_GL);
            LAS float* Nm = (LAS float*)(t.lds + R5_GR + c2 * R5_GRCH); LAS bf16_t* MKZ = (LAS bf16_t*)(t.lds + R5_GR + c2 * R5_GRCH + 1024); LAS bf16_t* MBK = (LAS bf16_t*)(t.lds + R5_GR + c2 * R5_GRCH + 1536);
            LAS bf16_t* MT = (LAS bf16_t*)(t.lds + R5_GR + c2 * R5_GRCH + 2560);
            { f32x4 gacc = (f32x4){0.f, 0.f, 0.f, 0.f};
#pragma unroll
              for (int ks = 0; ks < 2; ++ks) { const bf16x8 av = *(const LAS bf16x8*)(ZR + ((q & 2) ? 16 + l15 : l15) * 72 + 32 * ks + 8 * q4);
                  const bf16x8 bv = *(const LAS bf16x8*)(BK + ((q & 1) ? 16 + l15 : l15) * 72 + 32 * ks + 8 * q4);
                  gacc = __builtin_amdgcn_mfma_f32_16x16x32_bf16(av, bv, gacc, 0, 0, 0); }
#pragma unroll
              for (int i = 0; i < 4; ++i) { const int tt = 4 * q4 + i, j = l15; const bool keep = (q & 2) ? (j <= tt) : (j < tt); const float val = keep ? gacc[i] : 0.f;
                  if (q == 0) Nm[tt * 16 + j] = val; else if (q == 1) MKZ[tt * 16 + j] = (bf16_t)f2bf(val); else MBK[tt * 32 + (q == 3 ? 16 : 0) + j] = (bf16_t)f2bf(val); }
              if (q == 0) {
                  asm volatile("s_waitcnt lgkmcnt(0)" ::: "memory");
                  LAS float* DS = (LAS float*)(t.lds + R5_DS + w * 1024);
                  float x[4];
#pragma unroll
                  for (int i = 0; i < 4; ++i) x[i] = (4 * q4 + i == l15) ? 1.0f : 0.0f;
#pragma unroll
                  for (int bs = 0; bs < 4; ++bs) {
                      f32x4 nb[4];
#pragma unroll
                      for (int i = 0; i < 4; ++i) nb[i] = *(const LAS f32x4*)(Nm + (4 * q4 + i) * 16 + 4 * bs);
                      if (q4 == bs) { x[1] += nb[1][0] * x[0]; x[2] += nb[2][0] * x[0] + nb[2][1] * x[1]; x[3] += nb[3][0] * x[0] + nb[3][1] * x[1] + nb[3][2] * x[2];
#pragma unroll
                          for (int i = 0; i < 4; ++i) DS[(4 * bs + i) * 16 + l15] = x[i]; }
                      asm volatile("s_waitcnt lgkmcnt(0)" ::: "memory");
                      if (bs < 3 && q4 > bs) { float dj[4];
#pragma unroll
                          for (int j = 0; j < 4; ++j) dj[j] = DS[(4 * bs + j) * 16 + l15];
#pragma unroll
                          for (int i = 0; i < 4; ++i) x[i] += (nb[i][0] * dj[0] + nb[i][1] * dj[1]) + (nb[i][2] * dj[2] + nb[i][3] * dj[3]); }
                      asm volatile("" ::: "memory"); }
#pragma unroll
                  for (int i = 0; i < 4; ++i) MT[(4 * q4 + i) * 16 + l15] = (bf16_t)f2bf(x[i]); } }
            if (n + 1 < NCH) prep_finish(n + 1);
            if (n + 2 < NCH) prep_load(n + 2);
            if (n > 0) { const LAS float* ys = (const LAS float*)(t.lds + R5_YS + ((n - 1) & 1) * 8192 + c2 * 4096);
#pragma unroll
                for (int i = 0; i < 8; ++i) if (i < fcn) { const int tt = fst + i; Y[((size_t)bl * SROW + r5_seq(z, (n - 1) * R5_L) + sd * tt) * D + colb] = (bf16_t)f2bf(ys[tt * 64 + lane]); } }
            __syncthreads();
            {
              f32x4 Pz = (f32x4){0.f, 0.f, 0.f, 0.f}, Pr = Pz;
#pragma unroll
              for (int ks = 0; ks < 2; ++ks) { const f32x4 s0 = ST[2 * ks], s1 = ST[2 * ks + 1];
                  u32x4 p; p.x = pk2(s0[0], s0[1]); p.y = pk2(s0[2], s0[3]); p.z = pk2(s1[0], s1[1]); p.w = pk2(s1[2], s1[3]);
                  const bf16x8 bop = __builtin_bit_cast(bf16x8, p);
                  const LAS bf16_t* zr = ZR + l15 * 72 + 32 * ks + 4 * q4; const LAS bf16_t* rr = ZR + (16 + l15) * 72 + 32 * ks + 4 * q4;
                  const u32x2 z0 = *(const LAS u32x2*)zr, z1 = *(const LAS u32x2*)(zr + 16), r0 = *(const LAS u32x2*)rr, r1 = *(const LAS u32x2*)(rr + 16);
                  Pz = __builtin_amdgcn_mfma_f32_16x16x32_bf16(__builtin_bit_cast(bf16x8, (u32x4){z0.x, z0.y, z1.x, z1.y}), bop, Pz, 0, 0, 0);
                  Pr = __builtin_amdgcn_mfma_f32_16x16x32_bf16(__builtin_bit_cast(bf16x8, (u32x4){r0.x, r0.y, r1.x, r1.y}), bop, Pr, 0, 0, 0); }
              float vd[4];
#pragma unroll
              for (int i = 0; i < 4; ++i) vd[i] = Vs[(4 * q4 + i) * 64 + 16 * q + l15];
              const unsigned vp0 = pk2(vd[0], vd[1]), vp1 = pk2(vd[2], vd[3]);
              { const u32x2 m = *(const LAS u32x2*)(MKZ + l15 * 16 + 4 * q4);
                Pz = __builtin_amdgcn_mfma_f32_16x16x32_bf16(__builtin_bit_cast(bf16x8, (u32x4){m.x, m.y, 0u, 0u}), __builtin_bit_cast(bf16x8, (u32x4){vp0, vp1, 0u, 0u}), Pz, 0, 0, 0); }
              { float x[4];
                { const u32x2 mt = *(const LAS u32x2*)(MT + l15 * 16 + 4 * q4);
                  const f32x4 dv = __builtin_amdgcn_mfma_f32_16x16x32_bf16(__builtin_bit_cast(bf16x8, (u32x4){mt.x, mt.y, 0u, 0u}), __builtin_bit_cast(bf16x8, (u32x4){pk2(Pz[0], Pz[1]), pk2(Pz[2], Pz[3]), 0u, 0u}), (f32x4){0.f, 0.f, 0.f, 0.f}, 0, 0, 0);
                  x[0] = dv[0]; x[1] = dv[1]; x[2] = dv[2]; x[3] = dv[3]; }
                const unsigned dp0 = pk2(x[0], x[1]), dp1 = pk2(x[2], x[3]);
                const bf16x8 bdv = __builtin_bit_cast(bf16x8, (u32x4){dp0, dp1, vp0, vp1});
                { const u32x2 m0 = *(const LAS u32x2*)(MBK + l15 * 32 + 4 * q4), m1 = *(const LAS u32x2*)(MBK + l15 * 32 + 16 + 4 * q4);
                  Pr = __builtin_amdgcn_mfma_f32_16x16x32_bf16(__builtin_bit_cast(bf16x8, (u32x4){m0.x, m0.y, m1.x, m1.y}), bdv, Pr, 0, 0, 0); }
                { LAS float* ys = (LAS float*)(t.lds + R5_YS + (n & 1) * 8192 + c2 * 4096);
#pragma unroll
                  for (int i = 0; i < 4; ++i) ys[(4 * q4 + i) * 64 + 16 * q + l15] = Pr[i]; }
#pragma unroll
                for (int cb = 0; cb < 4; ++cb) { const LAS bf16_t* bt = BKT + (16 * cb + l15) * 40 + 4 * q4;
                    const u32x2 b0 = *(const LAS u32x2*)bt, k0 = *(const LAS u32x2*)(bt + 16);
                    ST[cb] = __builtin_amdgcn_mfma_f32_16x16x32_bf16(__builtin_bit_cast(bf16x8, (u32x4){b0.x, b0.y, k0.x, k0.y}), bdv, ST[cb], 0, 0, 0);
                    const f32x4 gl = *(const LAS f32x4*)(GL + 16 * cb + 4 * q4);
                    ST[cb] = ST[cb] * gl; } } }
            __syncthreads();
        }
        { const LAS float* ys = (const LAS float*)(t.lds + R5_YS + ((NCH - 1) & 1) * 8192 + c2 * 4096);
#pragma unroll
          for (int i = 0; i < 8; ++i) if (i < fcn) { const int tt = fst + i; Y[((size_t)bl * SROW + r5_seq(z, (NCH - 1) * R5_L) + sd * tt) * D + colb] = (bf16_t)f2bf(ys[tt * 64 + lane]); } }
        __syncthreads();
    }
}
__device__ __forceinline__ void r6_readout(const Tc& t, CArgs a, int jl, int layer, int g) {
    const bf16_t* Y0 = (const bf16_t*)(a->ws + WS_ACT + AR_Y), *Y1 = (const bf16_t*)(a->ws + WS_ACT + AR_Y + SLOT);
    const float* RK0 = (const float*)(a->ws + WS_ACT + AR_RK), *RK1 = RK0 + (size_t)TG * 32;
    const bf16_t* Vb = (layer == 0) ? (const bf16_t*)(a->ws + WS_VF) + (size_t)g * TG * D : (const bf16_t*)(a->ws + WS_ACT + AR_V);
    const bf16_t* Gb = (const bf16_t*)(a->ws + WS_ACT + AR_MIX + 4 * SLOT);
    bf16_t* Ao = (bf16_t*)(a->ws + WS_ACT + AR_AO) + (size_t)g * TG * D;
    const int sl = t.gw & 3, c0 = 512 * sl + 8 * t.lane, head = c0 >> 6;
    const float* lnw = a->in[I_LNW] + (size_t)jl * D + c0, *lnb = a->in[I_LNB] + (size_t)jl * D + c0;
    const f32x4 lw0 = *(const f32x4*)lnw, lw1 = *(const f32x4*)(lnw + 4), lb0 = *(const f32x4*)lnb, lb1 = *(const f32x4*)(lnb + 4);
    const float lw[8] = {lw0.x, lw0.y, lw0.z, lw0.w, lw1.x, lw1.y, lw1.z, lw1.w}, lb[8] = {lb0.x, lb0.y, lb0.z, lb0.w, lb1.x, lb1.y, lb1.z, lb1.w};
    const int rstep = t.ngw >> 2;
    for (int r0 = t.gw >> 2; r0 < TG; r0 += 2 * rstep) {
        u32x4 y0[2], y1[2], vv[2], gg[2]; float rk[2];
#pragma unroll
        for (int k = 0; k < 2; ++k) { const int r = r0 + k * rstep < TG ? r0 + k * rstep : r0; const size_t off = (size_t)r * D + c0;
            y0[k] = *(const u32x4*)(Y0 + off); y1[k] = *(const u32x4*)(Y1 + off); vv[k] = *(const u32x4*)(Vb + off); gg[k] = *(const u32x4*)(Gb + off);
            rk[k] = RK0[(size_t)r * 32 + head] + RK1[(size_t)r * 32 + head]; }
        asm volatile("" ::: "memory");
#pragma unroll
        for (int k = 0; k < 2; ++k) { const int r = r0 + k * rstep; if (r >= TG) break; const size_t off = (size_t)r * D + c0;
            const unsigned a0[4] = {y0[k].x, y0[k].y, y0[k].z, y0[k].w}, a1[4] = {y1[k].x, y1[k].y, y1[k].z, y1[k].w};
            const unsigned av[4] = {vv[k].x, vv[k].y, vv[k].z, vv[k].w}, ag[4] = {gg[k].x, gg[k].y, gg[k].z, gg[k].w};
            float y[8]; float s = 0.f;
#pragma unroll
            for (int i = 0; i < 4; ++i) { y[2 * i] = lo_bf(a0[i]) + lo_bf(a1[i]); y[2 * i + 1] = hi_bf(a0[i]) + hi_bf(a1[i]); s += y[2 * i] + y[2 * i + 1]; }
            s = sum8_(s);
            const float mean = s * (1.0f / 64.0f);
            float qq = 0.f;
#pragma unroll
            for (int i = 0; i < 8; ++i) { y[i] -= mean; qq += y[i] * y[i]; }
            qq = sum8_(qq);
            const float rstd = rsqrtf(qq * (1.0f / 64.0f) + 64e-5f);
            float o[8];
#pragma unroll
            for (int i = 0; i < 4; ++i) { o[2 * i] = (y[2 * i] * rstd * lw[2 * i] + lb[2 * i] + rk[k] * lo_bf(av[i])) * lo_bf(ag[i]);
                o[2 * i + 1] = (y[2 * i + 1] * rstd * lw[2 * i + 1] + lb[2 * i + 1] + rk[k] * hi_bf(av[i])) * hi_bf(ag[i]); }
            u32x4 w; w.x = pk2(o[0], o[1]); w.y = pk2(o[2], o[3]); w.z = pk2(o[4], o[5]); w.w = pk2(o[6], o[7]);
            *(u32x4*)(Ao + off) = w; }
        asm volatile("" ::: "memory");
    }
}

__device__ __forceinline__ void m3_conv(const Tc& t, CArgs a, int jl) {
    const bf16_t* U = (const bf16_t*)(a->ws + WS_ACT + AM_U);
    bf16_t* QK = (bf16_t*)(a->ws + WS_ACT + AM_QK);
    const int sl = t.gw & 7, c0 = 256 * sl + 4 * t.lane;
    const float* cw = a->in[I_CONVW] + (size_t)jl * 9 * D + c0;
    f32x4 wt[9];
#pragma unroll
    for (int k = 0; k < 9; ++k) wt[k] = *(const f32x4*)(cw + k * D);
    const f32x4 bias = *(const f32x4*)(a->in[I_CONVB] + (size_t)jl * D + c0);
    const float sc = c0 < 1024 ? 0.08838834764831845f : 1.0f;
    for (int row = t.gw >> 3; row < T; row += t.ngw >> 3) { const int s = row % SROW;
        f32x4 acc = bias;
        if (s < CTXL) {
#pragma unroll
            for (int dc = -1; dc <= 1; ++dc) if (s + dc >= 0 && s + dc < CTXL) { const u32x2 u = *(const u32x2*)(U + (size_t)(row + dc) * ULD + c0); const f32x4 w = wt[3 + dc + 1];
                acc.x += lo_bf(u.x) * w.x; acc.y += hi_bf(u.x) * w.y; acc.z += lo_bf(u.y) * w.z; acc.w += hi_bf(u.y) * w.w; }
        } else { const int i = s - CTXL, gr = i >> 6, gc = i & 63;
            u32x2 u[9];
#pragma unroll
            for (int dr = -1; dr <= 1; ++dr)
#pragma unroll
                for (int dc = -1; dc <= 1; ++dc) { const bool ok = (gr + dr >= 0) && (gr + dr < 32) && (gc + dc >= 0) && (gc + dc < 64);
                    u[(dr + 1) * 3 + dc + 1] = ok ? *(const u32x2*)(U + (size_t)(row + dr * 64 + dc) * ULD + c0) : (u32x2){0u, 0u}; }
#pragma unroll
            for (int k = 0; k < 9; ++k) { acc.x += lo_bf(u[k].x) * wt[k].x; acc.y += hi_bf(u[k].x) * wt[k].y; acc.z += lo_bf(u[k].y) * wt[k].z; acc.w += hi_bf(u[k].y) * wt[k].w; }
        }
        u32x2 w; w.x = pk2(siluf_(acc.x) * sc, siluf_(acc.y) * sc); w.y = pk2(siluf_(acc.z) * sc, siluf_(acc.w) * sc);
        *(u32x2*)(QK + (size_t)row * D + c0) = w;
    }
}

template <int CTRL> __device__ __forceinline__ float dppz_(float v) { return __int_as_float(__builtin_amdgcn_update_dpp(0, __float_as_int(v), CTRL, 0xF, 0xF, false)); }
template <int CTRL> __device__ __forceinline__ float dppm_(float v) { return __int_as_float(__builtin_amdgcn_update_dpp((int)0xff800000u, __float_as_int(v), CTRL, 0xF, 0xF, false)); }
constexpr int M4_QS = 136, M4_TS = 72;
constexpr int M4_SQ = 0, M4_SK = 17408, M4_SVT = 34816, M4_SWKT = 71680, M4_SP = 90112, M4_F = 99328;
__device__ __forceinline__ void m4_scan(const Tc& t, CArgs a) {
    LAS bf16_t* sQ = (LAS bf16_t*)(t.lds + M4_SQ); LAS bf16_t* sK = (LAS bf16_t*)(t.lds + M4_SK); LAS bf16_t* sVT = (LAS bf16_t*)(t.lds + M4_SVT);
    LAS bf16_t* sWKT = (LAS bf16_t*)(t.lds + M4_SWKT); LAS bf16_t* sP = (LAS bf16_t*)(t.lds + M4_SP);
    LAS float* fI = (LAS float*)(t.lds + M4_F);
    LAS float* fF = fI + 64;
    LAS float* fU = fI + 128;
    LAS float* fG = fI + 192;
    LAS float* fWI = fI + 256;
    LAS float* fEN = fI + 320;
    LAS float* fWS = fI + 384;
    LAS float* fRS = fI + 448;
    LAS float* fQN = fI + 576;
    LAS float* fN = fI + 640;
    LAS float* fSC = fI + 768;
    LAS float* fNP = fI + 832;
    const bf16_t* QK = (const bf16_t*)(a->ws + WS_ACT + AM_QK);
    const bf16_t* U = (const bf16_t*)(a->ws + WS_ACT + AM_U);
    const float* Gt = (const float*)(a->ws + WS_ACT + AM_G);
    const int tid = t.tid, lane = t.lane, w = t.wave, l15 = lane & 15, q4 = lane >> 4;
    for (int chain = t.bid; chain < 2 * NB * MH; chain += t.G) {
        const int z = chain / (NB * MH), b = (chain / MH) % NB, h = chain % MH;
        bf16_t* HZ = (bf16_t*)(a->ws + WS_ACT + (z == 0 ? AM_HB : AM_HZ1));
        f32x4 Cacc[8][2];
#pragma unroll
        for (int db = 0; db < 8; ++db)
#pragma unroll
            for (int e = 0; e < 2; ++e) Cacc[db][e] = (f32x4){0.f, 0.f, 0.f, 0.f};
        float m_old = 0.f;
        if (tid < 128) fN[tid] = 0.f;
        __syncthreads();
        const size_t rowb = (size_t)b * SROW; const int sdir = z == 0 ? 1 : -1;
        u32x4 pq[2], pkk[2], pvv[4]; float pgi = 0.f, pgf = 0.f;
#define M4_LOAD(chn) do { const int t0_ = (chn) * 64; const int sb_ = z == 0 ? t0_ : (t0_ < CTXL ? CTXL - 1 - t0_ : SROW + CTXL - 1 - t0_); \
            _Pragma("unroll") for (int rep = 0; rep < 2; ++rep) { const int cid = tid + 512 * rep, i = cid >> 4, cc = cid & 15; const size_t row = rowb + sb_ + sdir * i; \
                pq[rep] = *(const u32x4*)(QK + row * D + h * MDK + 8 * cc); pkk[rep] = *(const u32x4*)(QK + row * D + 1024 + h * MDK + 8 * cc); } \
            _Pragma("unroll") for (int rep = 0; rep < 4; ++rep) { const int cid = tid + 512 * rep, i = cid & 63, cc = cid >> 6; const size_t row = rowb + sb_ + sdir * i; \
                pvv[rep] = *(const u32x4*)(U + row * ULD + 2048 + h * MDV + 8 * cc); } \
            if (tid < 64) { const size_t row = rowb + sb_ + sdir * tid; pgi = Gt[row * 32 + z * 16 + h]; pgf = Gt[row * 32 + z * 16 + 8 + h]; } } while (0)
        M4_LOAD(0);
        for (int ch = 0; ch < SROW / 64; ++ch) {
            const int t0 = ch * 64;
            const int sbase = z == 0 ? t0 : (t0 < CTXL ? CTXL - 1 - t0 : SROW + CTXL - 1 - t0);
#pragma unroll
            for (int rep = 0; rep < 2; ++rep) { const int cid = tid + 512 * rep, i = cid >> 4, cc = cid & 15;
                *(LAS u32x4*)(sQ + i * M4_QS + 8 * cc) = pq[rep]; *(LAS u32x4*)(sK + i * M4_QS + 8 * cc) = pkk[rep]; }
#pragma unroll
            for (int rep = 0; rep < 4; ++rep) { const int cid = tid + 512 * rep, i = cid & 63, cc = cid >> 6;
                const unsigned wv[4] = {pvv[rep].x, pvv[rep].y, pvv[rep].z, pvv[rep].w};
#pragma unroll
                for (int jj = 0; jj < 4; ++jj) { sVT[(8 * cc + 2 * jj) * M4_TS + i] = (bf16_t)(wv[jj] & 0xffffu); sVT[(8 * cc + 2 * jj + 1) * M4_TS + i] = (bf16_t)(wv[jj] >> 16); } }
            if (ch > 0 && tid < 128) fN[tid] = fSC[0] * fN[tid] + ((fNP[tid] + fNP[128 + tid]) + (fNP[256 + tid] + fNP[384 + tid]));
            if (tid < 64) { fI[tid] = pgi; fF[tid] = pgf; }
            if (ch + 1 < SROW / 64) M4_LOAD(ch + 1);
            __syncthreads();
            if (w == 0) {
                const float ig = fI[lane], lf = fF[lane];
                float bc = lf;
                bc += dppz_<0x111>(bc); bc += dppz_<0x112>(bc); bc += dppz_<0x114>(bc); bc += dppz_<0x118>(bc);
                { const float t0 = rl_(bc, 15), t1 = rl_(bc, 31), t2 = rl_(bc, 47); bc += (lane >= 16 ? t0 : 0.f) + (lane >= 32 ? t1 : 0.f) + (lane >= 48 ? t2 : 0.f); }
                const float g = ig - bc;
                float pm = g;
                pm = fmaxf(pm, dppm_<0x111>(pm)); pm = fmaxf(pm, dppm_<0x112>(pm)); pm = fmaxf(pm, dppm_<0x114>(pm)); pm = fmaxf(pm, dppm_<0x118>(pm));
                { const float t0 = rl_(pm, 15), t1 = rl_(pm, 31), t2 = rl_(pm, 47); const float ninf = -__builtin_inff();
                  pm = fmaxf(pm, fmaxf(fmaxf(lane >= 16 ? t0 : ninf, lane >= 32 ? t1 : ninf), lane >= 48 ? t2 : ninf)); }
                const float b_end = rl_(bc, 63), pm_all = rl_(pm, 63);
                const float m_new = fmaxf(b_end + m_old, b_end + pm_all);
                const float mx = fmaxf(m_old, pm);
                fU[lane] = -mx; fG[lane] = g; fWI[lane] = __expf(m_old - mx); fEN[lane] = __expf(-mx - bc); fWS[lane] = __expf(b_end + g - m_new);
                if (lane == 0) { fSC[0] = __expf(b_end + m_old - m_new); fSC[1] = m_new; }
            }
            const int tb = w >> 1, jb0 = 2 * (w & 1);
            f32x4 St[2];
#pragma unroll
            for (int jj = 0; jj < 2; ++jj) { St[jj] = (f32x4){0.f, 0.f, 0.f, 0.f};
                if (jb0 + jj <= tb) {
#pragma unroll
                    for (int ks = 0; ks < 4; ++ks) { const bf16x8 av = *(const LAS bf16x8*)(sQ + (16 * tb + l15) * M4_QS + 32 * ks + 8 * q4);
                        const bf16x8 bv = *(const LAS bf16x8*)(sK + (16 * (jb0 + jj) + l15) * M4_QS + 32 * ks + 8 * q4);
                        St[jj] = __builtin_amdgcn_mfma_f32_16x16x32_bf16(av, bv, St[jj], 0, 0, 0); } } }
            __syncthreads();
            { float rs[4] = {0.f, 0.f, 0.f, 0.f};
#pragma unroll
              for (int jj = 0; jj < 2; ++jj) { const int j = 16 * (jb0 + jj) + l15; const float gj = fG[j];
#pragma unroll
                  for (int i = 0; i < 4; ++i) { const int tt = 16 * tb + 4 * q4 + i; const float val = (j <= tt) ? St[jj][i] * __expf(fU[tt] + gj) : 0.f;
                      rs[i] += val; sP[tt * M4_TS + j] = (bf16_t)f2bfa(val); } }
#pragma unroll
              for (int i = 0; i < 4; ++i) { float v = rs[i]; v = sum16_(v);
                  if (l15 == 0) fRS[(w & 1) * 64 + 16 * tb + 4 * q4 + i] = v; } }
            { const int d = tid & 127, jg = tid >> 7; unsigned pk[8]; float nn = 0.f;
#pragma unroll
              for (int jj = 0; jj < 8; ++jj) { const int j0 = 16 * jg + 2 * jj; const float w0 = fWS[j0] * bf2f(sK[j0 * M4_QS + d]), w1 = fWS[j0 + 1] * bf2f(sK[(j0 + 1) * M4_QS + d]);
                  nn += w0 + w1; pk[jj] = pk2a(w0, w1); }
              fNP[jg * 128 + d] = nn;
              *(LAS u32x4*)(sWKT + d * M4_TS + 16 * jg) = (u32x4){pk[0], pk[1], pk[2], pk[3]};
              *(LAS u32x4*)(sWKT + d * M4_TS + 16 * jg + 8) = (u32x4){pk[4], pk[5], pk[6], pk[7]}; }
            { const int tt = tid >> 3, dp = tid & 7; float s = 0.f;
#pragma unroll
              for (int dd = 0; dd < 16; ++dd) s += bf2f(sQ[tt * M4_QS + 16 * dp + dd]) * fN[16 * dp + dd];
              s = sum8_(s);
              if (dp == 0) fQN[tt] = s; }
            __syncthreads();
            asm volatile("s_waitcnt vmcnt(0)" ::: "memory");
            asm volatile("" : "+v"(pq[0]), "+v"(pq[1]), "+v"(pkk[0]), "+v"(pkk[1]));
            asm volatile("" : "+v"(pvv[0]), "+v"(pvv[1]), "+v"(pvv[2]), "+v"(pvv[3]), "+v"(pgi), "+v"(pgf));
#pragma unroll 1
            for (int x = 0; x < 4; ++x) {
                f32x4 acc[2];
                acc[0] = (f32x4){0.f, 0.f, 0.f, 0.f}; acc[1] = (f32x4){0.f, 0.f, 0.f, 0.f};
#pragma unroll
                for (int kb = 0; kb < 4; ++kb) {
                    const LAS bf16_t* qr = sQ + (16 * x + l15) * M4_QS + 32 * kb + 4 * q4;
                    const u32x2 lo = *(const LAS u32x2*)qr, hi = *(const LAS u32x2*)(qr + 16);
                    const bf16x8 aop = __builtin_bit_cast(bf16x8, (u32x4){lo.x, lo.y, hi.x, hi.y});
#pragma unroll
                    for (int e = 0; e < 2; ++e) { const f32x4 c0 = Cacc[2 * kb][e], c1 = Cacc[2 * kb + 1][e];
                        u32x4 p; p.x = pk2a(c0[0], c0[1]); p.y = pk2a(c0[2], c0[3]); p.z = pk2a(c1[0], c1[1]); p.w = pk2a(c1[2], c1[3]);
                        acc[e] = __builtin_amdgcn_mfma_f32_16x16x32_bf16(aop, __builtin_bit_cast(bf16x8, p), acc[e], 0, 0, 0); } }
                { const f32x4 wi = *(const LAS f32x4*)(fWI + 16 * x + 4 * q4); acc[0] = acc[0] * wi; acc[1] = acc[1] * wi; }
#pragma unroll
                for (int ks = 0; ks < 2; ++ks) { const bf16x8 aop = *(const LAS bf16x8*)(sP + (16 * x + l15) * M4_TS + 32 * ks + 8 * q4);
#pragma unroll
                    for (int e = 0; e < 2; ++e) { const bf16x8 bop = *(const LAS bf16x8*)(sVT + (16 * (2 * w + e) + l15) * M4_TS + 32 * ks + 8 * q4);
                        acc[e] = __builtin_amdgcn_mfma_f32_16x16x32_bf16(aop, bop, acc[e], 0, 0, 0); } }
#pragma unroll
                for (int i = 0; i < 4; ++i) { const int tt = 16 * x + 4 * q4 + i;
                    const float den = fWI[tt] * fQN[tt] + fRS[tt] + fRS[64 + tt]; const float dv = __builtin_amdgcn_rcpf(fmaxf(fabsf(den), fEN[tt]));
                    const size_t row = rowb + sbase + sdir * tt;
#pragma unroll
                    for (int e = 0; e < 2; ++e) HZ[row * D + h * MDV + 16 * (2 * w + e) + l15] = (bf16_t)f2bfa(acc[e][i] * dv); }
            }
            { const float dec = fSC[0];
#pragma unroll
              for (int db = 0; db < 8; ++db)
#pragma unroll
                  for (int e = 0; e < 2; ++e) Cacc[db][e] = Cacc[db][e] * dec;
#pragma unroll
              for (int ks = 0; ks < 2; ++ks) {
                  bf16x8 bop[2];
#pragma unroll
                  for (int e = 0; e < 2; ++e) bop[e] = *(const LAS bf16x8*)(sVT + (16 * (2 * w + e) + l15) * M4_TS + 32 * ks + 8 * q4);
#pragma unroll
                  for (int db = 0; db < 8; ++db) { const bf16x8 aop = *(const LAS bf16x8*)(sWKT + (16 * db + l15) * M4_TS + 32 * ks + 8 * q4);
#pragma unroll
                      for (int e = 0; e < 2; ++e) Cacc[db][e] = __builtin_amdgcn_mfma_f32_16x16x32_bf16(aop, bop[e], Cacc[db][e], 0, 0, 0); } }
 }
            m_old = fSC[1];
            __syncthreads();
        }
#undef M4_LOAD
    }
}

__device__ __forceinline__ void m5_readout(const Tc& t, CArgs a, int jl) {
    const bf16_t* H0 = (const bf16_t*)(a->ws + WS_ACT + AM_HB), *H1 = (const bf16_t*)(a->ws + WS_ACT + AM_HZ1);
    const bf16_t* U = (const bf16_t*)(a->ws + WS_ACT + AM_U);
    bf16_t* Ao = (bf16_t*)(a->ws + WS_ACT + AM_QK);
    const int sl = t.gw & 3, c0 = 512 * sl + 8 * t.lane;
    const float* nw = a->in[I_MNORMW] + (size_t)jl * D + c0;
    const f32x4 w0 = *(const f32x4*)nw, w1 = *(const f32x4*)(nw + 4);
    const float w8[8] = {w0.x, w0.y, w0.z, w0.w, w1.x, w1.y, w1.z, w1.w};
    const int rstep = t.ngw >> 2;
    for (int r0 = t.gw >> 2; r0 < T; r0 += 4 * rstep) {
        u32x4 h0[4], h1[4], ov[4];
#pragma unroll
        for (int k = 0; k < 4; ++k) { const int row = r0 + k * rstep < T ? r0 + k * rstep : r0; const size_t off = (size_t)row * D + c0;
            h0[k] = *(const u32x4*)(H0 + off); h1[k] = *(const u32x4*)(H1 + off); ov[k] = *(const u32x4*)(U + (size_t)row * ULD + 4096 + c0); }
        asm volatile("" ::: "memory");
#pragma unroll
        for (int k = 0; k < 4; ++k) { const int row = r0 + k * rstep; if (row >= T) break; const size_t off = (size_t)row * D + c0;
            const unsigned a0[4] = {h0[k].x, h0[k].y, h0[k].z, h0[k].w}, a1[4] = {h1[k].x, h1[k].y, h1[k].z, h1[k].w}, ao[4] = {ov[k].x, ov[k].y, ov[k].z, ov[k].w};
            float y[8]; float s = 0.f;
#pragma unroll
            for (int i = 0; i < 4; ++i) { y[2 * i] = lo_bf(a0[i]) + lo_bf(a1[i]); y[2 * i + 1] = hi_bf(a0[i]) + hi_bf(a1[i]); s += y[2 * i] + y[2 * i + 1]; }
            s = sum16_(s); s += shfl_xor_(s, 16, t.lane);
            const float mean = s * (1.0f / 256.0f);
            float qq = 0.f;
#pragma unroll
            for (int i = 0; i < 8; ++i) { y[i] -= mean; qq += y[i] * y[i]; }
            qq = sum16_(qq); qq += shfl_xor_(qq, 16, t.lane);
            const float rstd = rsqrtf(qq * (1.0f / 256.0f) + 1e-6f);
            float o[8];
#pragma unroll
            for (int i = 0; i < 4; ++i) { o[2 * i] = y[2 * i] * rstd * w8[2 * i] * sigmoidf_(lo_bf(ao[i])); o[2 * i + 1] = y[2 * i + 1] * rstd * w8[2 * i + 1] * sigmoidf_(hi_bf(ao[i])); }
            u32x4 wv; wv.x = pk2(o[0], o[1]); wv.y = pk2(o[2], o[3]); wv.z = pk2(o[4], o[5]); wv.w = pk2(o[6], o[7]);
            *(u32x4*)(Ao + off) = wv; }
        asm volatile("" ::: "memory");
    }
}

__device__ __forceinline__ void final_norm(const Tc& t, CArgs a) {
    const float* xres = (const float*)(a->ws + WS_XRES);
    f32x4 gg[8];
    { const f32x4* gp = (const f32x4*)a->in[I_FINALG] + t.lane;
#pragma unroll
      for (int j = 0; j < 8; ++j) gg[j] = gp[64 * j]; }
    for (int r0 = t.gw; r0 < NB * SEQ; r0 += 2 * t.ngw) {
        f32x4 v[2][8];
#pragma unroll
        for (int k = 0; k < 2; ++k) { const int r = r0 + k * t.ngw < NB * SEQ ? r0 + k * t.ngw : r0; const size_t row = (size_t)(r / SEQ) * SROW + CTXL + (r % SEQ);
            const f32x4* xr = (const f32x4*)(xres + row * D) + t.lane;
#pragma unroll
            for (int j = 0; j < 8; ++j) v[k][j] = xr[64 * j]; }
        asm volatile("" ::: "memory");
#pragma unroll
        for (int k = 0; k < 2; ++k) { const int r = r0 + k * t.ngw; if (r >= NB * SEQ) break;
            float ss = 0.f;
#pragma unroll
            for (int j = 0; j < 8; ++j) ss += (v[k][j].x * v[k][j].x + v[k][j].y * v[k][j].y) + (v[k][j].z * v[k][j].z + v[k][j].w * v[k][j].w);
            const float rstd = rsqrtf(wave_sum_dpp(ss) * (1.0f / D) + 1e-6f);
            f32x4* o = (f32x4*)(a->out + (size_t)r * D) + t.lane;
#pragma unroll
            for (int j = 0; j < 8; ++j) o[64 * j] = v[k][j] * rstd * gg[j]; }
        asm volatile("" ::: "memory");
    }
}
constexpr int NU_FULL = (T / 256) * (D / 256), NU_SKIP = (T / 9 * 8 / 256) * (D / 256);
constexpr int NSEG = 1 + 2 * (12 + 1 + 3) + 2 * (6 + 3) + 1;
enum { K_PRO = 0, K_RNORM, K_MIX, K_P3, K_P4, K_SCAN, K_READ, K_WO, K_MNORM, K_WIN, K_CONV, K_M4, K_M5, K_WOUT, K_FNORM, K_FIN, K_FOUT, K_FINAL };

__global__ void __launch_bounds__(512, 2) hybrid_fwd(Args args) {
    extern __shared__ __attribute__((aligned(16))) unsigned char lds_raw[];
    LAS unsigned char* const lds = (LAS unsigned char*)lds_raw;
    volatile LAS unsigned* MISC = (volatile LAS unsigned*)(lds + LDSCTL_OFF);
    if (threadIdx.x < 64) MISC[threadIdx.x] = 0u;
    __syncthreads();
    const int lo = args.ph_lo, hi = args.ph_hi;
    const bool fused = (hi - lo) > 1;
    unsigned* barw = (unsigned*)(args.ws + WS_CTL) + 4096;
    XcdBarrier bar; bar.bar = barw; bar.x = 0; bar.st = MISC + 8;
    if (fused) bar = xcd_barrier_post(barw, MISC + 8);
    int urot = 0;
#pragma unroll 1
    for (int seg = 0; seg < NSEG; ++seg) {
        int kind, layer = 0, g = 0;
        if (seg == 0) kind = K_PRO;
        else if (seg == NSEG - 1) kind = K_FINAL;
        else { const int s = seg - 1, pp = s / 25, r = s % 25;
            if (r < 16) { layer = 2 * pp; if (r < 12) { g = r / 6; kind = K_RNORM + r % 6; } else if (r == 12) kind = K_WO; else kind = K_FNORM + (r - 13); }
            else { layer = 2 * pp + 1; const int m = r - 16; kind = m < 6 ? K_MNORM + m : K_FNORM + (m - 6); } }
        const int jl = layer >> 1;
        if (seg >= lo && seg < hi) {
            const Tc t = mk_tc(lds); const CArgs a = opaque_args(); unsigned char* const act = a->ws + WS_ACT;
            int cmask = 0, crew_nu = 0, cj = 0, cl = 0;
            const bool isg = kind == K_P3 || kind == K_P4 || kind == K_WO || kind == K_WIN || kind == K_WOUT || kind == K_FIN || kind == K_FOUT;
            if (isg) {
                const int ng = kind == K_P3 ? (jl == 0 ? 6 : 7) : kind == K_P4 ? (jl == 0 ? 3 : 4) : 1;
                const unsigned char* wm = a->ws + WS_WMIX; const unsigned char* wf = a->ws + WS_WFFN;
                float* const X = (float*)(a->ws + WS_XRES); const float* const modl = (const float*)(a->ws + WS_MOD) + (size_t)layer * 17 * MODLD;
#pragma unroll 1
                for (int gi = 0; gi < ng; ++gi) {
                    const bf16_t* A; const bf16_t* Bt; int M = T, N = D, K = D, skip = 0;
                    pg8::EpiAny E; E.kind = 0; E.p0 = nullptr; E.p1 = nullptr; E.p2 = nullptr; E.p3 = nullptr; E.i0 = 0; E.i1 = 0; E.i2 = -1; E.s0 = 0; E.f0 = 0.f;
                    if (kind == K_P3) {
                        const int mi = gi == 0 ? 0 : gi == 1 ? 2 : gi == 2 ? 3 : gi == 3 ? 1 : gi == 4 ? 4 : gi == 5 ? 5 : 3;
                        const size_t wo = gi == 0 ? WM_R : gi == 1 ? WM_K : gi == 2 ? WM_V : gi == 3 ? WM_W1 : gi == 4 ? WM_A1 : gi == 5 ? WM_G1 : WM_V1;
                        bf16_t* vdst = (layer == 0) ? (bf16_t*)(a->ws + WS_VF) + (size_t)g * TG * D : (bf16_t*)(act + AR_V);
                        A = (const bf16_t*)(act + AR_MIX + (size_t)mi * SLOT); Bt = (const bf16_t*)(wm + wo); M = TG; N = gi < 3 ? D : 256;
                        E.p0 = gi == 0 ? (void*)(act + AR_R) : gi == 1 ? (void*)(act + AR_K) : gi == 2 ? (void*)vdst : (void*)(act + AR_LORA + (size_t)(gi - 3) * 9 * MiB);
                        E.i0 = N; E.i1 = gi == 3 ? 1 : gi == 5 ? 2 : 0;
                    } else if (kind == K_P4) {
                        const bf16_t* lora = (const bf16_t*)(act + AR_LORA);
                        A = lora + (size_t)gi * TG * 256; M = TG; K = 256;
                        if (gi < 2) { E.kind = 1; E.p0 = act + AR_MIX + (size_t)(2 * gi) * SLOT; E.s0 = (size_t)TG * D; E.p1 = a->in[gi == 0 ? I_W0 : I_A0] + (size_t)jl * 2 * D; E.f0 = gi == 0 ? -0.6065306597126334f : 1.0f;
                            Bt = (const bf16_t*)(wm + (gi == 0 ? WM_W2 : WM_A2)); N = 2 * D; }
                        else if (gi == 2) { E.p0 = act + AR_MIX + 4 * SLOT; E.i0 = D; Bt = (const bf16_t*)(wm + WM_G2); }
                        else { E.kind = 2; E.p0 = act + AR_V; E.p1 = (const bf16_t*)(a->ws + WS_VF) + (size_t)g * TG * D; E.p2 = a->in[I_V0] + (size_t)(jl - 1) * D; Bt = (const bf16_t*)(wm + WM_V2); }
                    } else if (kind == K_WO) {
                        E.kind = 3; E.p0 = X; E.p1 = modl + 2 * D; E.p2 = layer == 0 ? a->in[I_X] : nullptr; E.p3 = a->in[I_CTX];
                        A = (const bf16_t*)(act + AR_AO); Bt = (const bf16_t*)(wm + WM_O);
                    } else if (kind == K_WIN) {
                        E.p0 = act + AM_U; E.i0 = ULD; E.i2 = 24; E.p1 = act + AM_G; E.p2 = a->in[I_BGATE] + (size_t)jl * 32;
                        A = (const bf16_t*)(act + AM_HB); Bt = (const bf16_t*)(wm + WM_MIN); N = 6400;
                    } else if (kind == K_WOUT) {
                        E.kind = 3; E.p0 = X; E.p1 = modl + 2 * D; skip = layer == 3;
                        A = (const bf16_t*)(act + AM_QK); Bt = (const bf16_t*)(wm + WM_MOUT);
                    } else if (kind == K_FIN) {
                        E.kind = 4; E.p0 = act + AF_U; skip = layer == 3;
                        A = (const bf16_t*)(act + AF_H2); Bt = (const bf16_t*)(wf + WF_IN); N = 2 * DFF;
                    } else {
                        E.kind = 3; E.p0 = X; E.p1 = modl + 5 * D; skip = layer == 3;
                        A = (const bf16_t*)(act + AF_U); Bt = (const bf16_t*)(wf + WF_OUT); K = DFF;
                    }
                    run_gemm(t.lds, A, Bt, M, N, K, skip, E, urot);
                }
                if (kind == K_WO || kind == K_WOUT) { cmask = 8; cl = layer; crew_nu = (kind == K_WOUT && layer == 3) ? NU_SKIP : NU_FULL; }
                else if (kind == K_FOUT && layer < 3) { cmask = ((layer & 1) ? 1 : 2) | 4; cj = (layer + 1) >> 1; cl = layer + 1; crew_nu = NU_FULL; }
            } else if (kind == K_RNORM || kind == K_MNORM || kind == K_FNORM) {
                if (kind == K_RNORM && layer == 0 && g == 0) { cmask = 1 | 4; cj = 0; cl = 0; }
                const int which = kind == K_FNORM ? 1 : 0, rb = kind == K_RNORM ? g * TG : 0, nr = kind == K_RNORM ? TG : T;
                unsigned char* out = act + (kind == K_RNORM ? AR_H : kind == K_MNORM ? AM_HB : AF_H2);
                norm_rows<true>(t, a, layer, which, rb, nr, out, kind == K_RNORM && layer == 0);
            } else {
                switch (kind) {
                case K_PRO: ph_prologue(t, a); break;
                case K_MIX: r2_mix(t, a, jl); break;
                case K_SCAN: r5_scan(t, a, jl, layer, g); break;
                case K_READ: r6_readout(t, a, jl, layer, g); break;
                case K_CONV: m3_conv(t, a, jl); break;
                case K_M4: m4_scan(t, a); break;
                case K_M5: m5_readout(t, a, jl); break;
                default: final_norm(t, a); break;
                }
            }
            if (cmask) {
                const Tc t2 = mk_tc(lds); const CArgs a2 = opaque_args(); Tc ts = t2; bool in = true;
                if (crew_nu) in = tail_crew(t2, urot - crew_nu, crew_nu, ts);
                if (in) { __syncthreads();
                    if (cmask & 1) convert_rwkv(ts, a2, cj);
                    if (cmask & 2) convert_mlstm(ts, a2, cj);
                    if (cmask & 4) convert_ffn_in(ts, a2, cl);
                    if (cmask & 8) convert_ffn_out(ts, a2, cl); } }
        }
        if (fused && seg >= lo && seg + 1 < hi) xcd_barrier(bar);
    }
}

#ifndef MK_MULTI
#define MK_MULTI 0
#endif
extern "C" void kernel_launch(void* const* d_in, const int* in_sizes, int n_in, void* d_out, int out_size, void* d_ws, size_t ws_size, hipStream_t stream) {
    static int grid = 0;
    if (grid == 0) {
        if (n_in != NIN || ws_size < WS_END) { fprintf(stderr, "kernel_launch: unexpected n_in %d / ws %zu\n", n_in, ws_size); grid = -1; return; }
        int dev = 0, cus = 0, per_cu = 0;
        if (hipGetDevice(&dev) != hipSuccess || hipDeviceGetAttribute(&cus, hipDeviceAttributeMultiprocessorCount, dev) != hipSuccess) { grid = -1; return; }
        if (hipFuncSetAttribute((const void*)hybrid_fwd, hipFuncAttributeMaxDynamicSharedMemorySize, LDS_BYTES) != hipSuccess) { fprintf(stderr, "kernel_launch: hipFuncSetAttribute failed\n"); grid = -1; return; }
        if (hipOccupancyMaxActiveBlocksPerMultiprocessor(&per_cu, (const void*)hybrid_fwd, 512, LDS_BYTES) != hipSuccess || per_cu < 1)
            fprintf(stderr, "kernel_launch: occupancy query reports %d workgroups per CU\n", per_cu);
        (void)hipGetLastError();
        grid = cus;
    }
    if (grid < 0) return;
    if (hipMemsetAsync((char*)d_ws + WS_CTL, 0, CTL_ZERO_BYTES, stream) != hipSuccess) return;
    Args a{};
    for (int i = 0; i < NIN; ++i) a.in[i] = (const float*)d_in[i];
    a.out = (float*)d_out; a.ws = (unsigned char*)d_ws;
#if MK_MULTI
    for (int s = 0; s < NSEG; ++s) { a.ph_lo = s; a.ph_hi = s + 1; hipLaunchKernelGGL(hybrid_fwd, dim3(grid), dim3(512), LDS_BYTES, stream, a); }
#else
    a.ph_lo = 0; a.ph_hi = NSEG;
    hipLaunchKernelGGL(hybrid_fwd, dim3(grid), dim3(512), LDS_BYTES, stream, a);
#endif
}
```

Before: 18.46 ms.

## Unroll phase dispatch into static control flow and pipeline scan decay cumsum

The persistent kernel's generic segment loop with a runtime kind switch and a type-erased EpiAny epilogue is replaced by straight-line per-layer code. Each GEMM now gets its concrete epilogue type and a compile-time skip-context order, so there is no runtime dispatch and the instantiations are specialised. In the RWKV scan, the decay prefix sum moves from redundant per-wave computation into a dedicated wave that computes it several chunks ahead into double-buffered LDS, and that same wave also handles the Y output writeback. Some compiler scheduling fences in the residual epilogue are removed. Code size grows, and the work balance inside the scan shifts toward the dedicated wave.

```diff
diff --git a/kernel.hip b/kernel.hip
--- a/kernel.hip
+++ b/kernel.hip
@@ -151,13 +151,13 @@
 struct Gemm { const bf16_t* A; const bf16_t* Bt; int M, N, K; };
 
 struct StaticOrder {
-    int nM, nN, nwg, G, c, skip;
-    __host__ __device__ void init(int M, int N, int G_, int c_, int skip_ = 0) { nM = M / BM; nN = N / BM; nwg = nM * nN; G = G_; c = c_; skip = skip_; }
+    int nM, nN, nwg, G, c;
+    __host__ __device__ void init(int M, int N, int G_, int c_) { nM = M / BM; nN = N / BM; nwg = nM * nN; G = G_; c = c_; }
     __host__ __device__ bool next(int i, Unit& u) const {
         const long L = (long)i * G + c; if (L >= nwg) return false;
         int wgid = (int)L; { const int q = nwg / NXCD, r = nwg % NXCD, xcd = wgid % NXCD, off = wgid / NXCD; wgid = (xcd < r ? xcd * (q + 1) : r * (q + 1) + (xcd - r) * q) + off; }
         const int nig = WGM * nN, gid = wgid / nig, fm = gid * WGM, gsz = (nM - fm) < WGM ? (nM - fm) : WGM;
-        u.pm = fm + ((wgid % nig) % gsz); u.pn = (wgid % nig) / gsz; if (skip) u.pm += (u.pm >> 3) + 1; return true;
+        u.pm = fm + ((wgid % nig) % gsz); u.pn = (wgid % nig) / gsz; return true;
     }
     __device__ __forceinline__ void a_ready(const Unit&) const {}
     __device__ __forceinline__ void done(const Unit&) const {}
@@ -170,7 +170,7 @@
     const int K = g.K, nt = K / BK;
     unsigned voffA[2], voffB[2];
 #pragma unroll
-    for (int i = 0; i < 2; ++i) { int R, C; stage_rc(tid * 16 + i * 8192, R, C); const int Rb = E.perm() ? ((R & ~31) + perm32(R & 31)) : R;
+    for (int i = 0; i < 2; ++i) { int R, C; stage_rc(tid * 16 + i * 8192, R, C); const int Rb = Epi::PERM ? ((R & ~31) + perm32(R & 31)) : R;
         voffA[i] = (unsigned)(R * K + C) * 2u; voffB[i] = (unsigned)(Rb * K + C) * 2u; }
     const size_t kstep = (size_t)(BK * 2);
     const size_t hstep = (size_t)HALF * K * 2;
@@ -255,8 +255,7 @@
             }
         }
         if constexpr (ALIGN_EPI) { if (wr == 0) PG8_BAR; }
-        if constexpr (!Epi::AFTER_DRAIN) { int wr_ = wr, wc_ = wc, fr_ = fr, fq_ = fq; asm volatile("" : "+s"(wr_), "+s"(wc_), "+v"(fr_), "+v"(fq_));
-            E(acc, cur, wr_, wc_, fr_, fq_); S.done(cur); }
+        if constexpr (!Epi::AFTER_DRAIN) { E(acc, cur, wr, wc, fr, fq); S.done(cur); }
         if (!has_next) break;
 #pragma unroll
         for (int a = 0; a < 2; ++a)
@@ -289,7 +288,7 @@
 typedef const f32x4 (&AccRef)[2][2][4][2];
 
 struct EpiStore {
-    static constexpr bool PERM = true, AFTER_DRAIN = false; __device__ __forceinline__ bool perm() const { return true; }
+    static constexpr bool PERM = true, AFTER_DRAIN = false;
     bf16_t* O; int ldc; int act; int split_cols; size_t split_stride; int gate_pn; float* G; const float* bgate;
     __device__ __forceinline__ void operator()(AccRef acc, const Unit& u, int wr, int wc, int fr, int fq) const {
         const int row0 = u.pm * BM + wr * 64 + fr;
@@ -334,7 +333,7 @@
 };
 
 struct EpiSigAff {
-    static constexpr bool PERM = true, AFTER_DRAIN = false; __device__ __forceinline__ bool perm() const { return true; }
+    static constexpr bool PERM = true, AFTER_DRAIN = false;
     bf16_t* O; size_t split_stride; const float* bias; float scale;
     __device__ __forceinline__ void operator()(AccRef acc, const Unit& u, int wr, int wc, int fr, int fq) const {
         const int row0 = u.pm * BM + wr * 64 + fr;
@@ -359,7 +358,7 @@
 };
 
 struct EpiVmix {
-    static constexpr bool PERM = true, AFTER_DRAIN = false; __device__ __forceinline__ bool perm() const { return true; }
+    static constexpr bool PERM = true, AFTER_DRAIN = false;
     bf16_t* V; const bf16_t* VF; const float* v0;
     __device__ __forceinline__ void operator()(AccRef acc, const Unit& u, int wr, int wc, int fr, int fq) const {
         const int row0 = u.pm * BM + wr * 64 + fr; const int col0 = u.pn * BM + wc * 32 + 8 * fq;
@@ -396,7 +395,7 @@
 };
 
 struct EpiResid {
-    static constexpr bool PERM = false, AFTER_DRAIN = false; __device__ __forceinline__ bool perm() const { return false; }
+    static constexpr bool PERM = false, AFTER_DRAIN = false;
     float* X; const float* gate; int tile0; const float* srcx; const float* srcc;
     __device__ __forceinline__ void operator()(AccRef acc, const Unit& u, int wr, int wc, int fr, int fq) const {
         const int gpm = tile0 + u.pm; const int b = gpm / 9, tix = gpm % 9; const int idx = (tix == 0) ? 16 : b;
@@ -413,13 +412,11 @@
 #define RES_LD(dstv, ai_, m_) do { const size_t off_ = (size_t)(rloc + (ai_) * HALF + (m_) * 16) * D + col0; _Pragma("unroll") for (int bj = 0; bj < 2; ++bj) _Pragma("unroll") for (int n = 0; n < 2; ++n) \
             dstv[bj][n] = *(const f32x4*)(src + off_ + bj * HALF + n * 16); } while (0)
 #define RES_FMA(srcv, ai_, m_) do { _Pragma("unroll") for (int bj = 0; bj < 2; ++bj) _Pragma("unroll") for (int n = 0; n < 2; ++n) ac[ai_][bj][m_][n] = srcv[bj][n] + gv[bj][n] * ac[ai_][bj][m_][n]; } while (0)
-#define RES_F asm volatile("" ::: "memory")
-        RES_LD(xa, 0, 0); RES_LD(xb, 0, 1); RES_F;
-        RES_FMA(xa, 0, 0); RES_LD(xa, 0, 2); RES_F; RES_FMA(xb, 0, 1); RES_LD(xb, 0, 3); RES_F;
-        RES_FMA(xa, 0, 2); RES_LD(xa, 1, 0); RES_F; RES_FMA(xb, 0, 3); RES_LD(xb, 1, 1); RES_F;
-        RES_FMA(xa, 1, 0); RES_LD(xa, 1, 2); RES_F; RES_FMA(xb, 1, 1); RES_LD(xb, 1, 3); RES_F;
+        RES_LD(xa, 0, 0); RES_LD(xb, 0, 1);
+        RES_FMA(xa, 0, 0); RES_LD(xa, 0, 2); RES_FMA(xb, 0, 1); RES_LD(xb, 0, 3);
+        RES_FMA(xa, 0, 2); RES_LD(xa, 1, 0); RES_FMA(xb, 0, 3); RES_LD(xb, 1, 1);
+        RES_FMA(xa, 1, 0); RES_LD(xa, 1, 2); RES_FMA(xb, 1, 1); RES_LD(xb, 1, 3);
         RES_FMA(xa, 1, 2); RES_FMA(xb, 1, 3);
-#undef RES_F
 #undef RES_LD
 #undef RES_FMA
         asm volatile("" ::: "memory");
@@ -435,7 +432,7 @@
 };
 
 struct EpiSwiglu {
-    static constexpr bool PERM = true, AFTER_DRAIN = false; __device__ __forceinline__ bool perm() const { return true; }
+    static constexpr bool PERM = true, AFTER_DRAIN = false;
     bf16_t* O;
     __device__ __forceinline__ void operator()(AccRef acc, const Unit& u, int wr, int wc, int fr, int fq) const {
         const int row0 = u.pm * BM + wr * 64 + fr; const int col0 = u.pn * HALF + wc * 32 + 8 * fq;
@@ -450,37 +447,20 @@
                 *(u32x4*)rowp = w; }
     }
 };
-struct EpiAny {
-    static constexpr bool AFTER_DRAIN = false;
-    int kind;
-    void* p0; const void* p1; const void* p2; const void* p3; int i0, i1, i2; size_t s0; float f0;
-    __device__ __forceinline__ bool perm() const { return kind != 3; }
-    __device__ __forceinline__ void operator()(AccRef acc, const Unit& u, int wr, int wc, int fr, int fq) const {
-        switch (kind) {
-        case 0: { EpiStore e{(bf16_t*)p0, i0, i1, 0, 0, i2, (float*)const_cast<void*>(p1), (const float*)p2}; e(acc, u, wr, wc, fr, fq); break; }
-        case 1: { EpiSigAff e{(bf16_t*)p0, s0, (const float*)p1, f0}; e(acc, u, wr, wc, fr, fq); break; }
-        case 2: { EpiVmix e{(bf16_t*)p0, (const bf16_t*)p1, (const float*)p2}; e(acc, u, wr, wc, fr, fq); break; }
-        case 3: { EpiResid e{(float*)p0, (const float*)p1, 0, (const float*)p2, (const float*)p3}; e(acc, u, wr, wc, fr, fq); break; }
-        default: { EpiSwiglu e{(bf16_t*)p0}; e(acc, u, wr, wc, fr, fq); break; }
-        }
-    }
+}
+
+namespace pg8 {
+struct SkipCtxOrder : StaticOrder {
+    __device__ __forceinline__ bool next(int i, Unit& u) const { if (!StaticOrder::next(i, u)) return false; u.pm = u.pm + (u.pm >> 3) + 1; return true; }
 };
 }
-
-template <class Epi>
-__device__ __forceinline__ void run_gemm_t(LAS unsigned char* lds, const pg8::Gemm& g, const pg8::StaticOrder& S, const Epi& E) { pg8::gemm_phase<Epi, pg8::StaticOrder, GP_ALIGN, GP_SP2>(lds, g, S, E); }
-__device__ __forceinline__ void run_gemm(LAS unsigned char* lds, const bf16_t* A, const bf16_t* Bt, int M, int N, int K, int skip, const pg8::EpiAny& E, int& urot) {
+template <class Epi, bool SKIPCTX = false>
+__device__ __forceinline__ void run_gemm(LAS unsigned char* lds, const bf16_t* A, const bf16_t* Bt, int M, int N, int K, const Epi& E, int& urot) {
     pg8::Gemm g{A, Bt, M, N, K};
-    const int G = (int)gridDim.x; const int Meff = skip ? (M / 9) * 8 : M; const int nwg = (Meff / 256) * (N / 256);
+    const int G = (int)gridDim.x; const int Meff = SKIPCTX ? (M / 9) * 8 : M; const int nwg = (Meff / 256) * (N / 256);
     const int c = ((int)blockIdx.x + G - (urot % G)) % G;
-    pg8::StaticOrder S; S.init(Meff, N, G, c, skip);
-    switch (E.kind) {
-    case 0: { pg8::EpiStore e{(bf16_t*)E.p0, E.i0, E.i1, 0, 0, E.i2, (float*)const_cast<void*>(E.p1), (const float*)E.p2}; run_gemm_t(lds, g, S, e); break; }
-    case 1: { pg8::EpiSigAff e{(bf16_t*)E.p0, E.s0, (const float*)E.p1, E.f0}; run_gemm_t(lds, g, S, e); break; }
-    case 2: { pg8::EpiVmix e{(bf16_t*)E.p0, (const bf16_t*)E.p1, (const float*)E.p2}; run_gemm_t(lds, g, S, e); break; }
-    case 3: { pg8::EpiResid e{(float*)E.p0, (const float*)E.p1, 0, (const float*)E.p2, (const float*)E.p3}; run_gemm_t(lds, g, S, e); break; }
-    default: { pg8::EpiSwiglu e{(bf16_t*)E.p0}; run_gemm_t(lds, g, S, e); break; }
-    }
+    if constexpr (SKIPCTX) { pg8::SkipCtxOrder S; S.init(Meff, N, G, c); pg8::gemm_phase<Epi, pg8::SkipCtxOrder, GP_ALIGN, GP_SP2>(lds, g, S, E); }
+    else { pg8::StaticOrder S; S.init(M, N, G, c); pg8::gemm_phase<Epi, pg8::StaticOrder, GP_ALIGN, GP_SP2>(lds, g, S, E); }
     urot += nwg;
 }
 struct Args { const float* in[NIN]; float* out; unsigned char* ws; int ph_lo, ph_hi; };
@@ -696,7 +676,7 @@
 constexpr int R5_DS = R5_GR + 2 * R5_GRCH;
 constexpr int R5_YS = R5_DS + 8 * 1024;
 constexpr int R5_PW = R5_YS + 2 * 2 * 4096;
-constexpr int R5_END = R5_PW + 8 * 4096;
+constexpr int R5_END = R5_PW + 4 * 4096;
 static_assert(R5_END <= LDSCTL_OFF, "scan LDS");
 __device__ __forceinline__ int r5_seq(int z, int tt) { return z == 0 ? tt : (tt < CTXL ? CTXL - 1 - tt : SROW + CTXL - 1 - tt); }
 
@@ -715,21 +695,17 @@
         f32x4 ST[4];
 #pragma unroll
         for (int cb = 0; cb < 4; ++cb) ST[cb] = (f32x4){0.f, 0.f, 0.f, 0.f};
-        const int pst = q == 0 ? 0 : 6 * (q - 1), npass = q == 0 ? 0 : (q == 3 ? 2 : 3), plast = pst + 2 * npass;
-        const int fst = q == 1 ? 0 : q == 2 ? 4 : 8, fcn = q == 0 ? 0 : (q == 3 ? 8 : 4);
+        const int pst = q == 0 ? 0 : 6 * (q - 1), npass = q == 0 ? 0 : (q == 3 ? 2 : 3);
         const int hf = lane >> 5, pi = lane & 31;
-        unsigned pe[16], pr[3], pk[3], pv[3], pa[3];
+        unsigned ce[8], pr[3], pk[3], pv[3], pa[3];
         const int sd = z == 0 ? 1 : -1;
         const bf16_t* Eh = E + (size_t)bl * SROW * D + (size_t)h * 64; const bf16_t* Rh = R + (size_t)bl * SROW * D + (size_t)h * 64; const bf16_t* Kh = Kb + (size_t)bl * SROW * D + (size_t)h * 64;
         const bf16_t* Vh = Vb + (size_t)bl * SROW * D + (size_t)h * 64; const bf16_t* Ah = Aa + (size_t)bl * SROW * D + (size_t)h * 64;
-        LAS f32x2* PW = (LAS f32x2*)(t.lds + R5_PW + w * 4096);
         f32x2 kkc2, kac2, rkc2;
         { const size_t c0 = (size_t)jl * D + (size_t)h * 64 + 2 * pi; kkc2 = *(const f32x2*)(a->in[I_KK] + c0); kac2 = *(const f32x2*)(a->in[I_KA] + c0); rkc2 = *(const f32x2*)(a->in[I_RK] + c0); }
         auto prep_load = [&](int n) {
             if (q == 0) return;
             const int s0 = r5_seq(z, n * R5_L); const unsigned rlo = (unsigned)(sd > 0 ? s0 : s0 - 15) * (unsigned)D;
-#pragma unroll
-            for (int i = 0; i < 16; ++i) if (i < plast) pe[i] = *(const unsigned*)(Eh + rlo + (unsigned)((sd > 0 ? i : 15 - i) * D) + 2u * (unsigned)pi);
 #pragma unroll
             for (int ps = 0; ps < 3; ++ps) if (ps < npass) { const int st = pst + 2 * ps + hf; const unsigned off = rlo + (unsigned)((sd > 0 ? st : 15 - st) * D) + 2u * (unsigned)pi;
                 pr[ps] = *(const unsigned*)(Rh + off); pk[ps] = *(const unsigned*)(Kh + off); pv[ps] = *(const unsigned*)(Vh + off); pa[ps] = *(const unsigned*)(Ah + off); }
@@ -740,11 +716,8 @@
             LAS unsigned char* cbuf = t.lds + (n & 1) * R5_BUF + c2 * R5_CH;
             LAS bf16_t* ZR = (LAS bf16_t*)(cbuf + R5_ZR); LAS bf16_t* BK = (LAS bf16_t*)(cbuf + R5_BK); LAS bf16_t* BKT = (LAS bf16_t*)(cbuf + R5_BKT);
             LAS float* Vs = (LAS float*)(cbuf + R5_V); LAS float* GL = (LAS float*)(cbuf + R5_GL);
-            f32x2 lg = {0.f, 0.f};
-#pragma unroll
-            for (int i = 0; i < 16; ++i) if (i < plast) { lg = lg + (f32x2){lo_bf(pe[i]), hi_bf(pe[i])}; PW[i * 32 + pi] = lg; }
-            if (q == 3 && hf == 0) *(LAS f32x2*)(GL + 2 * pi) = (f32x2){__expf(lg.x), __expf(lg.y)};
-            asm volatile("s_waitcnt lgkmcnt(0)" ::: "memory");
+            const LAS f32x2* PW = (const LAS f32x2*)(t.lds + R5_PW + ((n & 1) * 2 + c2) * 4096);
+            if (q == 3 && hf == 0) { const f32x2 lg = PW[15 * 32 + pi]; *(LAS f32x2*)(GL + 2 * pi) = (f32x2){__expf(lg.x), __expf(lg.y)}; }
             const int s0 = r5_seq(z, n * R5_L); float rkv[3] = {0.f, 0.f, 0.f};
 #pragma unroll
             for (int ps = 0; ps < 3; ++ps) if (ps < npass) { const int st = pst + 2 * ps + hf;
@@ -765,8 +738,29 @@
 #pragma unroll
                 for (int ps = 0; ps < 3; ++ps) if (ps < npass) RKo[((size_t)bl * SROW + s0 + sd * (pst + 2 * ps + hf)) * 32 + h] = rkv[ps]; }
         };
+        auto cum_load = [&](int m) {
+            const int s0 = r5_seq(z, m * R5_L); const unsigned rlo = (unsigned)(sd > 0 ? s0 : s0 - 15) * (unsigned)D;
+#pragma unroll
+            for (int j = 0; j < 8; ++j) { const int i = 8 * hf + j; ce[j] = *(const unsigned*)(Eh + rlo + (unsigned)((sd > 0 ? i : 15 - i) * D) + 2u * (unsigned)pi); }
+        };
+        auto cum_finish = [&](int m) {
+            LAS f32x2* PW = (LAS f32x2*)(t.lds + R5_PW + ((m & 1) * 2 + c2) * 4096);
+            f32x2 cs[8]; f32x2 lg = {0.f, 0.f};
+#pragma unroll
+            for (int j = 0; j < 8; ++j) { lg = lg + (f32x2){lo_bf(ce[j]), hi_bf(ce[j])}; cs[j] = lg; }
+            if (hf == 0) {
+#pragma unroll
+                for (int j = 0; j < 8; ++j) PW[j * 32 + pi] = cs[j]; }
+            asm volatile("s_waitcnt lgkmcnt(0)" ::: "memory");
+            const f32x2 base = PW[7 * 32 + pi];
+            if (hf == 1) {
+#pragma unroll
+                for (int j = 0; j < 8; ++j) PW[(8 + j) * 32 + pi] = cs[j] + base; }
+        };
         constexpr int NCH = SROW / R5_L;
-        prep_load(0); prep_finish(0); prep_load(1);
+        if (q == 0) { cum_load(0); cum_finish(0); cum_load(1); cum_finish(1); cum_load(2); } else prep_load(0);
+        __syncthreads();
+        prep_finish(0); prep_load(1);
         __syncthreads();
         for (int n = 0; n < NCH; ++n) {
             LAS unsigned char* cbuf = t.lds + (n & 1) * R5_BUF + c2 * R5_CH;
@@ -807,9 +801,12 @@
                   for (int i = 0; i < 4; ++i) MT[(4 * q4 + i) * 16 + l15] = (bf16_t)f2bf(x[i]); } }
             if (n + 1 < NCH) prep_finish(n + 1);
             if (n + 2 < NCH) prep_load(n + 2);
-            if (n > 0) { const LAS float* ys = (const LAS float*)(t.lds + R5_YS + ((n - 1) & 1) * 8192 + c2 * 4096);
-#pragma unroll
-                for (int i = 0; i < 8; ++i) if (i < fcn) { const int tt = fst + i; Y[((size_t)bl * SROW + r5_seq(z, (n - 1) * R5_L) + sd * tt) * D + colb] = (bf16_t)f2bf(ys[tt * 64 + lane]); } }
+            if (q == 0) {
+                if (n + 2 < NCH) cum_finish(n + 2);
+                if (n + 3 < NCH) cum_load(n + 3);
+                if (n > 0) { const LAS float* ys = (const LAS float*)(t.lds + R5_YS + ((n - 1) & 1) * 8192 + c2 * 4096);
+#pragma unroll
+                    for (int tt = 0; tt < 16; ++tt) Y[((size_t)bl * SROW + r5_seq(z, (n - 1) * R5_L) + sd * tt) * D + colb] = (bf16_t)f2bf(ys[tt * 64 + lane]); } }
             __syncthreads();
             {
               f32x4 Pz = (f32x4){0.f, 0.f, 0.f, 0.f}, Pr = Pz;
@@ -846,9 +843,9 @@
                     ST[cb] = ST[cb] * gl; } } }
             __syncthreads();
         }
-        { const LAS float* ys = (const LAS float*)(t.lds + R5_YS + ((NCH - 1) & 1) * 8192 + c2 * 4096);
-#pragma unroll
-          for (int i = 0; i < 8; ++i) if (i < fcn) { const int tt = fst + i; Y[((size_t)bl * SROW + r5_seq(z, (NCH - 1) * R5_L) + sd * tt) * D + colb] = (bf16_t)f2bf(ys[tt * 64 + lane]); } }
+        if (q == 0) { const LAS float* ys = (const LAS float*)(t.lds + R5_YS + ((NCH - 1) & 1) * 8192 + c2 * 4096);
+#pragma unroll
+          for (int tt = 0; tt < 16; ++tt) Y[((size_t)bl * SROW + r5_seq(z, (NCH - 1) * R5_L) + sd * tt) * D + colb] = (bf16_t)f2bf(ys[tt * 64 + lane]); }
         __syncthreads();
     }
 }
@@ -1147,7 +1144,6 @@
 }
 constexpr int NU_FULL = (T / 256) * (D / 256), NU_SKIP = (T / 9 * 8 / 256) * (D / 256);
 constexpr int NSEG = 1 + 2 * (12 + 1 + 3) + 2 * (6 + 3) + 1;
-enum { K_PRO = 0, K_RNORM, K_MIX, K_P3, K_P4, K_SCAN, K_READ, K_WO, K_MNORM, K_WIN, K_CONV, K_M4, K_M5, K_WOUT, K_FNORM, K_FIN, K_FOUT, K_FINAL };
 
 __global__ void __launch_bounds__(512, 2) hybrid_fwd(Args args) {
     extern __shared__ __attribute__((aligned(16))) unsigned char lds_raw[];
@@ -1160,90 +1156,98 @@
     unsigned* barw = (unsigned*)(args.ws + WS_CTL) + 4096;
     XcdBarrier bar; bar.bar = barw; bar.x = 0; bar.st = MISC + 8;
     if (fused) bar = xcd_barrier_post(barw, MISC + 8);
+    int seg = 0;
     int urot = 0;
-#pragma unroll 1
-    for (int seg = 0; seg < NSEG; ++seg) {
-        int kind, layer = 0, g = 0;
-        if (seg == 0) kind = K_PRO;
-        else if (seg == NSEG - 1) kind = K_FINAL;
-        else { const int s = seg - 1, pp = s / 25, r = s % 25;
-            if (r < 16) { layer = 2 * pp; if (r < 12) { g = r / 6; kind = K_RNORM + r % 6; } else if (r == 12) kind = K_WO; else kind = K_FNORM + (r - 13); }
-            else { layer = 2 * pp + 1; const int m = r - 16; kind = m < 6 ? K_MNORM + m : K_FNORM + (m - 6); } }
+#define ACTIVE (seg >= lo && seg < hi)
+#define PH_BEGIN const Tc t = mk_tc(lds); const CArgs a = opaque_args(); unsigned char* const act = a->ws + WS_ACT; (void)act; (void)t;
+#define SEAM() do { if (fused && seg >= lo && seg + 1 < hi) xcd_barrier(bar); ++seg; } while (0)
+
+    if (ACTIVE) { PH_BEGIN ph_prologue(t, a); }
+    SEAM();
+    for (int layer = 0; layer < 4; ++layer) {
         const int jl = layer >> 1;
-        if (seg >= lo && seg < hi) {
-            const Tc t = mk_tc(lds); const CArgs a = opaque_args(); unsigned char* const act = a->ws + WS_ACT;
-            int cmask = 0, crew_nu = 0, cj = 0, cl = 0;
-            const bool isg = kind == K_P3 || kind == K_P4 || kind == K_WO || kind == K_WIN || kind == K_WOUT || kind == K_FIN || kind == K_FOUT;
-            if (isg) {
-                const int ng = kind == K_P3 ? (jl == 0 ? 6 : 7) : kind == K_P4 ? (jl == 0 ? 3 : 4) : 1;
-                const unsigned char* wm = a->ws + WS_WMIX; const unsigned char* wf = a->ws + WS_WFFN;
-                float* const X = (float*)(a->ws + WS_XRES); const float* const modl = (const float*)(a->ws + WS_MOD) + (size_t)layer * 17 * MODLD;
-#pragma unroll 1
-                for (int gi = 0; gi < ng; ++gi) {
-                    const bf16_t* A; const bf16_t* Bt; int M = T, N = D, K = D, skip = 0;
-                    pg8::EpiAny E; E.kind = 0; E.p0 = nullptr; E.p1 = nullptr; E.p2 = nullptr; E.p3 = nullptr; E.i0 = 0; E.i1 = 0; E.i2 = -1; E.s0 = 0; E.f0 = 0.f;
-                    if (kind == K_P3) {
-                        const int mi = gi == 0 ? 0 : gi == 1 ? 2 : gi == 2 ? 3 : gi == 3 ? 1 : gi == 4 ? 4 : gi == 5 ? 5 : 3;
-                        const size_t wo = gi == 0 ? WM_R : gi == 1 ? WM_K : gi == 2 ? WM_V : gi == 3 ? WM_W1 : gi == 4 ? WM_A1 : gi == 5 ? WM_G1 : WM_V1;
-                        bf16_t* vdst = (layer == 0) ? (bf16_t*)(a->ws + WS_VF) + (size_t)g * TG * D : (bf16_t*)(act + AR_V);
-                        A = (const bf16_t*)(act + AR_MIX + (size_t)mi * SLOT); Bt = (const bf16_t*)(wm + wo); M = TG; N = gi < 3 ? D : 256;
-                        E.p0 = gi == 0 ? (void*)(act + AR_R) : gi == 1 ? (void*)(act + AR_K) : gi == 2 ? (void*)vdst : (void*)(act + AR_LORA + (size_t)(gi - 3) * 9 * MiB);
-                        E.i0 = N; E.i1 = gi == 3 ? 1 : gi == 5 ? 2 : 0;
-                    } else if (kind == K_P4) {
-                        const bf16_t* lora = (const bf16_t*)(act + AR_LORA);
-                        A = lora + (size_t)gi * TG * 256; M = TG; K = 256;
-                        if (gi < 2) { E.kind = 1; E.p0 = act + AR_MIX + (size_t)(2 * gi) * SLOT; E.s0 = (size_t)TG * D; E.p1 = a->in[gi == 0 ? I_W0 : I_A0] + (size_t)jl * 2 * D; E.f0 = gi == 0 ? -0.6065306597126334f : 1.0f;
-                            Bt = (const bf16_t*)(wm + (gi == 0 ? WM_W2 : WM_A2)); N = 2 * D; }
-                        else if (gi == 2) { E.p0 = act + AR_MIX + 4 * SLOT; E.i0 = D; Bt = (const bf16_t*)(wm + WM_G2); }
-                        else { E.kind = 2; E.p0 = act + AR_V; E.p1 = (const bf16_t*)(a->ws + WS_VF) + (size_t)g * TG * D; E.p2 = a->in[I_V0] + (size_t)(jl - 1) * D; Bt = (const bf16_t*)(wm + WM_V2); }
-                    } else if (kind == K_WO) {
-                        E.kind = 3; E.p0 = X; E.p1 = modl + 2 * D; E.p2 = layer == 0 ? a->in[I_X] : nullptr; E.p3 = a->in[I_CTX];
-                        A = (const bf16_t*)(act + AR_AO); Bt = (const bf16_t*)(wm + WM_O);
-                    } else if (kind == K_WIN) {
-                        E.p0 = act + AM_U; E.i0 = ULD; E.i2 = 24; E.p1 = act + AM_G; E.p2 = a->in[I_BGATE] + (size_t)jl * 32;
-                        A = (const bf16_t*)(act + AM_HB); Bt = (const bf16_t*)(wm + WM_MIN); N = 6400;
-                    } else if (kind == K_WOUT) {
-                        E.kind = 3; E.p0 = X; E.p1 = modl + 2 * D; skip = layer == 3;
-                        A = (const bf16_t*)(act + AM_QK); Bt = (const bf16_t*)(wm + WM_MOUT);
-                    } else if (kind == K_FIN) {
-                        E.kind = 4; E.p0 = act + AF_U; skip = layer == 3;
-                        A = (const bf16_t*)(act + AF_H2); Bt = (const bf16_t*)(wf + WF_IN); N = 2 * DFF;
-                    } else {
-                        E.kind = 3; E.p0 = X; E.p1 = modl + 5 * D; skip = layer == 3;
-                        A = (const bf16_t*)(act + AF_U); Bt = (const bf16_t*)(wf + WF_OUT); K = DFF;
+        if ((layer & 1) == 0) {
+            for (int g = 0; g < NGRP; ++g) {
+                if (ACTIVE) { PH_BEGIN if (g == 0 && layer == 0) { convert_rwkv(t, a, 0); convert_ffn_in(t, a, 0); }
+                    norm_rows<true>(t, a, layer, 0, g * TG, TG, act + AR_H, layer == 0); }
+                SEAM();
+                if (ACTIVE) { PH_BEGIN r2_mix(t, a, jl); }
+                SEAM();
+                if (ACTIVE) {
+                    PH_BEGIN const bf16_t* wm = (const bf16_t*)(a->ws + WS_WMIX);
+                    bf16_t* vdst = (layer == 0) ? (bf16_t*)(a->ws + WS_VF) + (size_t)g * TG * D : (bf16_t*)(act + AR_V);
+                    const bf16_t* mix[6];
+#pragma unroll
+                    for (int m = 0; m < 6; ++m) mix[m] = (const bf16_t*)(act + AR_MIX + (size_t)m * SLOT);
+                    for (int q = 0; q < 7; ++q) {
+                        if (q == 6 && jl == 0) break;
+                        const bf16_t* A = q == 0 ? mix[0] : q == 1 ? mix[2] : q == 2 ? mix[3] : q == 3 ? mix[1] : q == 4 ? mix[4] : q == 5 ? mix[5] : mix[3];
+                        const size_t wo = q == 0 ? WM_R : q == 1 ? WM_K : q == 2 ? WM_V : q == 3 ? WM_W1 : q == 4 ? WM_A1 : q == 5 ? WM_G1 : WM_V1;
+                        bf16_t* O = q == 0 ? (bf16_t*)(act + AR_R) : q == 1 ? (bf16_t*)(act + AR_K) : q == 2 ? vdst : (bf16_t*)(act + AR_LORA + (size_t)(q - 3) * 9 * MiB);
+                        const int N = q < 3 ? D : 256; const int actf = q == 3 ? 1 : q == 5 ? 2 : 0;
+                        pg8::EpiStore E{O, N, actf, 0, 0, -1, nullptr, nullptr};
+                        run_gemm(t.lds, A, (const bf16_t*)((const char*)wm + wo), TG, N, D, E, urot);
                     }
-                    run_gemm(t.lds, A, Bt, M, N, K, skip, E, urot);
                 }
-                if (kind == K_WO || kind == K_WOUT) { cmask = 8; cl = layer; crew_nu = (kind == K_WOUT && layer == 3) ? NU_SKIP : NU_FULL; }
-                else if (kind == K_FOUT && layer < 3) { cmask = ((layer & 1) ? 1 : 2) | 4; cj = (layer + 1) >> 1; cl = layer + 1; crew_nu = NU_FULL; }
-            } else if (kind == K_RNORM || kind == K_MNORM || kind == K_FNORM) {
-                if (kind == K_RNORM && layer == 0 && g == 0) { cmask = 1 | 4; cj = 0; cl = 0; }
-                const int which = kind == K_FNORM ? 1 : 0, rb = kind == K_RNORM ? g * TG : 0, nr = kind == K_RNORM ? TG : T;
-                unsigned char* out = act + (kind == K_RNORM ? AR_H : kind == K_MNORM ? AM_HB : AF_H2);
-                norm_rows<true>(t, a, layer, which, rb, nr, out, kind == K_RNORM && layer == 0);
-            } else {
-                switch (kind) {
-                case K_PRO: ph_prologue(t, a); break;
-                case K_MIX: r2_mix(t, a, jl); break;
-                case K_SCAN: r5_scan(t, a, jl, layer, g); break;
-                case K_READ: r6_readout(t, a, jl, layer, g); break;
-                case K_CONV: m3_conv(t, a, jl); break;
-                case K_M4: m4_scan(t, a); break;
-                case K_M5: m5_readout(t, a, jl); break;
-                default: final_norm(t, a); break;
+                SEAM();
+                if (ACTIVE) {
+                    PH_BEGIN const bf16_t* wm = (const bf16_t*)(a->ws + WS_WMIX);
+                    const bf16_t* lora = (const bf16_t*)(act + AR_LORA);
+                    for (int q = 0; q < 2; ++q) {
+                        pg8::EpiSigAff E{(bf16_t*)(act + AR_MIX + (size_t)(2 * q) * SLOT), (size_t)TG * D, a->in[q == 0 ? I_W0 : I_A0] + (size_t)jl * 2 * D, q == 0 ? -0.6065306597126334f : 1.0f};
+                        run_gemm(t.lds, lora + (size_t)q * TG * 256, (const bf16_t*)((const char*)wm + (q == 0 ? WM_W2 : WM_A2)), TG, 2 * D, 256, E, urot);
+                    }
+                    { pg8::EpiStore E{(bf16_t*)(act + AR_MIX + 4 * SLOT), D, 0, 0, 0, -1, nullptr, nullptr};
+                      run_gemm(t.lds, lora + (size_t)2 * TG * 256, (const bf16_t*)((const char*)wm + WM_G2), TG, D, 256, E, urot); }
+                    if (jl > 0) { pg8::EpiVmix E{(bf16_t*)(act + AR_V), (const bf16_t*)(a->ws + WS_VF) + (size_t)g * TG * D, a->in[I_V0] + (size_t)(jl - 1) * D};
+                      run_gemm(t.lds, lora + (size_t)3 * TG * 256, (const bf16_t*)((const char*)wm + WM_V2), TG, D, 256, E, urot); }
                 }
+                SEAM();
+                if (ACTIVE) { PH_BEGIN r5_scan(t, a, jl, layer, g); }
+                SEAM();
+                if (ACTIVE) { PH_BEGIN r6_readout(t, a, jl, layer, g); }
+                SEAM();
             }
-            if (cmask) {
-                const Tc t2 = mk_tc(lds); const CArgs a2 = opaque_args(); Tc ts = t2; bool in = true;
-                if (crew_nu) in = tail_crew(t2, urot - crew_nu, crew_nu, ts);
-                if (in) { __syncthreads();
-                    if (cmask & 1) convert_rwkv(ts, a2, cj);
-                    if (cmask & 2) convert_mlstm(ts, a2, cj);
-                    if (cmask & 4) convert_ffn_in(ts, a2, cl);
-                    if (cmask & 8) convert_ffn_out(ts, a2, cl); } }
+            if (ACTIVE) { PH_BEGIN pg8::EpiResid E{(float*)(a->ws + WS_XRES), (const float*)(a->ws + WS_MOD) + (size_t)layer * 17 * MODLD + 2 * D, 0, layer == 0 ? a->in[I_X] : nullptr, a->in[I_CTX]};
+                run_gemm(t.lds, (const bf16_t*)(act + AR_AO), (const bf16_t*)(a->ws + WS_WMIX + WM_O), T, D, D, E, urot);
+                { const Tc t2 = mk_tc(lds); const CArgs a2 = opaque_args(); Tc ts; if (tail_crew(t2, urot - NU_FULL, NU_FULL, ts)) { __syncthreads(); convert_ffn_out(ts, a2, layer); } } }
+            SEAM();
+        } else {
+            if (ACTIVE) { PH_BEGIN norm_rows<true>(t, a, layer, 0, 0, T, act + AM_HB); }
+            SEAM();
+            if (ACTIVE) { PH_BEGIN pg8::EpiStore E{(bf16_t*)(act + AM_U), ULD, 0, 0, 0, 24, (float*)(act + AM_G), a->in[I_BGATE] + (size_t)jl * 32};
+                run_gemm(t.lds, (const bf16_t*)(act + AM_HB), (const bf16_t*)(a->ws + WS_WMIX + WM_MIN), T, 6400, D, E, urot); }
+            SEAM();
+            if (ACTIVE) { PH_BEGIN m3_conv(t, a, jl); }
+            SEAM();
+            if (ACTIVE) { PH_BEGIN m4_scan(t, a); }
+            SEAM();
+            if (ACTIVE) { PH_BEGIN m5_readout(t, a, jl); }
+            SEAM();
+            if (ACTIVE) { PH_BEGIN pg8::EpiResid E{(float*)(a->ws + WS_XRES), (const float*)(a->ws + WS_MOD) + (size_t)layer * 17 * MODLD + 2 * D, 0, nullptr, nullptr};
+                if (layer == 3) run_gemm<pg8::EpiResid, true>(t.lds, (const bf16_t*)(act + AM_QK), (const bf16_t*)(a->ws + WS_WMIX + WM_MOUT), T, D, D, E, urot);
+                else run_gemm(t.lds, (const bf16_t*)(act + AM_QK), (const bf16_t*)(a->ws + WS_WMIX + WM_MOUT), T, D, D, E, urot);
+                { const Tc t2 = mk_tc(lds); const CArgs a2 = opaque_args(); Tc ts; const int nu = layer == 3 ? NU_SKIP : NU_FULL; if (tail_crew(t2, urot - nu, nu, ts)) { __syncthreads(); convert_ffn_out(ts, a2, layer); } } }
+            SEAM();
         }
-        if (fused && seg >= lo && seg + 1 < hi) xcd_barrier(bar);
-    }
+        if (ACTIVE) { PH_BEGIN norm_rows<true>(t, a, layer, 1, 0, T, act + AF_H2); }
+        SEAM();
+        if (ACTIVE) { PH_BEGIN pg8::EpiSwiglu E{(bf16_t*)(act + AF_U)};
+            if (layer == 3) run_gemm<pg8::EpiSwiglu, true>(t.lds, (const bf16_t*)(act + AF_H2), (const bf16_t*)(a->ws + WS_WFFN + WF_IN), T, 2 * DFF, D, E, urot);
+            else run_gemm(t.lds, (const bf16_t*)(act + AF_H2), (const bf16_t*)(a->ws + WS_WFFN + WF_IN), T, 2 * DFF, D, E, urot); }
+        SEAM();
+        if (ACTIVE) { PH_BEGIN pg8::EpiResid E{(float*)(a->ws + WS_XRES), (const float*)(a->ws + WS_MOD) + (size_t)layer * 17 * MODLD + 5 * D, 0, nullptr, nullptr};
+            if (layer == 3) run_gemm<pg8::EpiResid, true>(t.lds, (const bf16_t*)(act + AF_U), (const bf16_t*)(a->ws + WS_WFFN + WF_OUT), T, D, DFF, E, urot);
+            else run_gemm(t.lds, (const bf16_t*)(act + AF_U), (const bf16_t*)(a->ws + WS_WFFN + WF_OUT), T, D, DFF, E, urot);
+            if (layer < 3) { const Tc t2 = mk_tc(lds); const CArgs a2 = opaque_args(); Tc ts; if (tail_crew(t2, urot - NU_FULL, NU_FULL, ts)) { __syncthreads();
+                if (layer & 1) convert_rwkv(ts, a2, (layer + 1) >> 1); else convert_mlstm(ts, a2, (layer + 1) >> 1);
+                convert_ffn_in(ts, a2, layer + 1); } } }
+        SEAM();
+    }
+    if (ACTIVE) { PH_BEGIN final_norm(t, a); }
+#undef ACTIVE
+#undef SEAM
+#undef PH_BEGIN
 }
 
 #ifndef MK_MULTI
```

Result: no change. 18.18 ms (-1.5%).
